# Kernel tuning notes

Hardware: AMD Instinct MI355X
Metric: run time of the kernel (lower is better)

Reference implementation:

```python
"""Hybrid decoder layer (Hymba-style parallel head groups) with adaLN conditioning.

One layer:
  mod = SiLU(c) @ W_ada + b_ada -> (shift1, scale1, gate1, shift2, scale2, gate2)
  h   = RMSNorm(x) * (1 + scale1) + shift1
  u   = h @ W_in  (single combined projection; columns split among head groups)
    conv group (1024 ch):  y_conv = B * causal_depthwise_conv3(C * H)
    NSA group (8 heads x 128, 2 kv heads): compressed / selected / sliding-window
        branches, each with its own K/V columns, combined by sigmoid gates
  x   = x + gate1 * ([RMSNorm(y_conv) | RMSNorm(y_nsa)] @ W_out)
  h   = RMSNorm(x) * (1 + scale2) + shift2
  x   = x + gate2 * (relu(h @ W1)^2 @ W2)
Output: RMSNorm(x).
Inputs: x (BATCH, SEQ, D_MODEL), c (BATCH, D_MODEL), per-layer weights stacked on a
leading DEPTH axis. Output: (BATCH, SEQ, D_MODEL).
"""
import jax, jax.numpy as jnp
from jax import lax
import numpy as np

D_MODEL = 2048
BATCH = 4
SEQ = 8192
DEPTH = 1

D_MIX = D_MODEL
D_CONV = D_MIX // 2
CONV_WIDTH = 3
N_HEADS = 8
HEAD_DIM = 128
D_ATTN = N_HEADS * HEAD_DIM
N_KV_HEADS = 2
GQA_GROUP = N_HEADS // N_KV_HEADS
D_KV = N_KV_HEADS * HEAD_DIM
N_BRANCH = 3
CMP_LEN = 32
CMP_STRIDE = 16
CMP_HIDDEN = 256
SLC_LEN = 64
N_SLC = 16
WINDOW = 512
Q_BLOCK = 128
ROPE_THETA = 10000.0
D_FF = 4 * D_MODEL
EPS = 1e-6
FORCE_BONUS = 1e4
D_IN = 3 * D_CONV + D_ATTN + 2 * N_BRANCH * D_KV + N_BRANCH * N_HEADS


def rms_norm(x, g):
    xf = x.astype(jnp.float32)
    y = xf * lax.rsqrt(jnp.mean(xf * xf, axis=-1, keepdims=True) + EPS)
    return (y * g.astype(jnp.float32)).astype(x.dtype)


def modulate(h, shift, scale):
    return h * (1 + scale[:, None, :]) + shift[:, None, :]


def rope_tables(seq):
    inv = ROPE_THETA ** (-jnp.arange(0, HEAD_DIM, 2, dtype=jnp.float32) / HEAD_DIM)
    ang = jnp.arange(seq, dtype=jnp.float32)[:, None] * inv[None, :]
    return jnp.cos(ang), jnp.sin(ang)


def apply_rope(x, cos, sin):
    xf = x.astype(jnp.float32)
    x1, x2 = jnp.split(xf, 2, axis=-1)
    c = cos[:, None, :]
    s = sin[:, None, :]
    return jnp.concatenate([x1 * c - x2 * s, x2 * c + x1 * s], axis=-1).astype(x.dtype)


def masked_softmax(s, mask):
    s = jnp.where(mask, s, jnp.finfo(jnp.float32).min)
    p = jax.nn.softmax(s, axis=-1)
    return jnp.where(mask, p, 0.0)


def split_points():
    sizes = [D_CONV, D_CONV, D_CONV, D_ATTN] + [D_KV] * (2 * N_BRANCH) + [N_BRANCH * N_HEADS]
    return [int(v) for v in np.cumsum(sizes)[:-1]]


def short_conv_mixer(u_b, u_c, u_h, conv_w, conv_b):
    v = u_c * u_h
    S = v.shape[1]
    vp = jnp.pad(v, ((0, 0), (CONV_WIDTH - 1, 0), (0, 0)))
    z = conv_b + sum(conv_w[k] * vp[:, k:k + S] for k in range(CONV_WIDTH))
    return u_b * z


def compress(kv, pe, w1, w2):
    S = kv.shape[2]
    n_cmp = (S - CMP_LEN) // CMP_STRIDE + 1
    idx = jnp.arange(n_cmp)[:, None] * CMP_STRIDE + jnp.arange(CMP_LEN)[None, :]
    blocks = kv[:, :, idx, :] + pe
    flat = blocks.reshape(blocks.shape[:3] + (CMP_LEN * HEAD_DIM,))
    return jax.nn.gelu(flat @ w1) @ w2


def nsa_attention(q, k_cmp, v_cmp, k_slc, v_slc, k_win, v_win, gates):
    B, _, S, _ = q.shape
    n_cmp = k_cmp.shape[2]
    n_slc = S // SLC_LEN
    top = min(N_SLC, n_slc)
    n_qb = S // Q_BLOCK
    scale = HEAD_DIM ** -0.5
    cmp_end = jnp.arange(n_cmp) * CMP_STRIDE + CMP_LEN - 1
    ci = jnp.arange(n_cmp)[:, None]
    sj = jnp.arange(n_slc)[None, :]
    cmp_to_slc = ((ci * CMP_STRIDE <= sj * SLC_LEN + SLC_LEN - 1)
                  & (ci * CMP_STRIDE + CMP_LEN - 1 >= sj * SLC_LEN)).astype(jnp.float32)
    k_blocks = k_slc.reshape(B, N_KV_HEADS, n_slc, SLC_LEN, HEAD_DIM)
    v_blocks = v_slc.reshape(B, N_KV_HEADS, n_slc, SLC_LEN, HEAD_DIM)
    pad = ((0, 0), (0, 0), (WINDOW, 0), (0, 0))
    k_wp = jnp.pad(k_win, pad)
    v_wp = jnp.pad(v_win, pad)
    bi = jnp.arange(B)[:, None, None, None]
    gi = jnp.arange(N_KV_HEADS)[None, :, None, None]
    blk_ids = jnp.arange(n_slc)[None, :]
    in_blk = jnp.arange(SLC_LEN)

    def one_block(qb):
        qs = qb * Q_BLOCK
        t = qs + jnp.arange(Q_BLOCK)
        qbk = lax.dynamic_slice_in_dim(q, qs, Q_BLOCK, axis=2).reshape(
            B, N_KV_HEADS, GQA_GROUP, Q_BLOCK, HEAD_DIM)
        s = jnp.einsum('bgrqd,bgnd->bgrqn', qbk, k_cmp).astype(jnp.float32) * scale
        p_cmp = masked_softmax(s, cmp_end[None, :] <= t[:, None])
        o_cmp = jnp.einsum('bgrqn,bgnd->bgrqd', p_cmp.astype(v_cmp.dtype), v_cmp)
        imp = jnp.einsum('bgrqn,nj->bgqj', p_cmp, cmp_to_slc)
        cur = (t // SLC_LEN)[:, None]
        valid = blk_ids * SLC_LEN <= t[:, None]
        forced = (blk_ids == 0) | (blk_ids == cur) | (blk_ids == cur - 1)
        score = jnp.where(valid, imp + jnp.where(forced, FORCE_BONUS, 0.0), -1.0)
        _, sel = lax.top_k(score, top)
        k_sel = k_blocks[bi, gi, sel].reshape(B, N_KV_HEADS, Q_BLOCK, top * SLC_LEN, HEAD_DIM)
        v_sel = v_blocks[bi, gi, sel].reshape(B, N_KV_HEADS, Q_BLOCK, top * SLC_LEN, HEAD_DIM)
        pos = (sel[..., None] * SLC_LEN + in_blk).reshape(B, N_KV_HEADS, Q_BLOCK, top * SLC_LEN)
        s = jnp.einsum('bgrqd,bgqkd->bgrqk', qbk, k_sel).astype(jnp.float32) * scale
        p = masked_softmax(s, (pos <= t[:, None])[:, :, None])
        o_slc = jnp.einsum('bgrqk,bgqkd->bgrqd', p.astype(v_sel.dtype), v_sel)
        kw = lax.dynamic_slice_in_dim(k_wp, qs, WINDOW + Q_BLOCK, axis=2)
        vw = lax.dynamic_slice_in_dim(v_wp, qs, WINDOW + Q_BLOCK, axis=2)
        kpos = (qs - WINDOW + jnp.arange(WINDOW + Q_BLOCK))[None, :]
        wmask = (kpos >= 0) & (kpos <= t[:, None]) & (kpos > t[:, None] - WINDOW)
        s = jnp.einsum('bgrqd,bgkd->bgrqk', qbk, kw).astype(jnp.float32) * scale
        p = masked_softmax(s, wmask)
        o_win = jnp.einsum('bgrqk,bgkd->bgrqd', p.astype(vw.dtype), vw)
        g = lax.dynamic_slice_in_dim(gates, qs, Q_BLOCK, axis=1).reshape(
            B, Q_BLOCK, N_KV_HEADS, GQA_GROUP, N_BRANCH).transpose(0, 2, 3, 1, 4)
        return g[..., 0:1] * o_cmp + g[..., 1:2] * o_slc + g[..., 2:3] * o_win

    out = lax.map(one_block, jnp.arange(n_qb))
    return out.transpose(1, 0, 4, 2, 3, 5).reshape(B, S, D_ATTN)


def setup_inputs(seed: int = 0) -> dict:
    key = jax.random.key(seed)
    ks = jax.random.split(key, 24)
    f32 = jnp.float32

    def nrm(k, shape, s):
        return jax.random.normal(k, shape, f32) * s

    L = DEPTH
    return {
        "x": nrm(ks[0], (BATCH, SEQ, D_MODEL), 1.0),
        "c": nrm(ks[1], (BATCH, D_MODEL), 1.0),
        "w_ada": nrm(ks[2], (L, D_MODEL, 6 * D_MODEL), 0.5 * D_MODEL ** -0.5),
        "b_ada": nrm(ks[3], (L, 6 * D_MODEL), 0.02),
        "norm1_g": 1.0 + nrm(ks[4], (L, D_MODEL), 0.02),
        "w_in": nrm(ks[5], (L, D_MODEL, D_IN), D_MODEL ** -0.5),
        "conv_w": nrm(ks[6], (L, CONV_WIDTH, D_CONV), CONV_WIDTH ** -0.5),
        "conv_b": nrm(ks[7], (L, D_CONV), 0.02),
        "cmp_pe_k": nrm(ks[8], (L, CMP_LEN, HEAD_DIM), 0.1),
        "cmp_pe_v": nrm(ks[9], (L, CMP_LEN, HEAD_DIM), 0.1),
        "cmp_w1_k": nrm(ks[10], (L, CMP_LEN * HEAD_DIM, CMP_HIDDEN), (CMP_LEN * HEAD_DIM) ** -0.5),
        "cmp_w2_k": nrm(ks[11], (L, CMP_HIDDEN, HEAD_DIM), CMP_HIDDEN ** -0.5),
        "cmp_w1_v": nrm(ks[12], (L, CMP_LEN * HEAD_DIM, CMP_HIDDEN), (CMP_LEN * HEAD_DIM) ** -0.5),
        "cmp_w2_v": nrm(ks[13], (L, CMP_HIDDEN, HEAD_DIM), CMP_HIDDEN ** -0.5),
        "gnorm_conv_g": 1.0 + nrm(ks[14], (L, D_CONV), 0.02),
        "gnorm_attn_g": 1.0 + nrm(ks[15], (L, D_ATTN), 0.02),
        "w_out": nrm(ks[16], (L, D_MIX, D_MODEL), D_MIX ** -0.5),
        "norm2_g": 1.0 + nrm(ks[17], (L, D_MODEL), 0.02),
        "w_ff1": nrm(ks[18], (L, D_MODEL, D_FF), D_MODEL ** -0.5),
        "w_ff2": nrm(ks[19], (L, D_FF, D_MODEL), D_FF ** -0.5),
        "normf_g": 1.0 + nrm(ks[20], (D_MODEL,), 0.02),
    }


def reference(x, c, w_ada, b_ada, norm1_g, w_in, conv_w, conv_b, cmp_pe_k, cmp_pe_v,
              cmp_w1_k, cmp_w2_k, cmp_w1_v, cmp_w2_v, gnorm_conv_g, gnorm_attn_g,
              w_out, norm2_g, w_ff1, w_ff2, normf_g):
    B, S, _ = x.shape
    cos, sin = rope_tables(S)
    mod_all = jnp.einsum('bd,ldm->lbm', jax.nn.silu(c), w_ada) + b_ada[:, None, :]
    cuts = split_points()

    def kv_heads(t, rope):
        t = t.reshape(B, S, N_KV_HEADS, HEAD_DIM)
        if rope:
            t = apply_rope(t, cos, sin)
        return t.transpose(0, 2, 1, 3)

    for l in range(DEPTH):
        sh1, sc1, g1, sh2, sc2, g2 = jnp.split(mod_all[l], 6, axis=-1)
        h = modulate(rms_norm(x, norm1_g[l]), sh1, sc1)
        u = h @ w_in[l]
        u_b, u_c, u_h, q, kc, vc, ksl, vsl, kwn, vwn, gl = jnp.split(u, cuts, axis=-1)
        y_conv = short_conv_mixer(u_b, u_c, u_h, conv_w[l], conv_b[l])
        q = apply_rope(q.reshape(B, S, N_HEADS, HEAD_DIM), cos, sin).transpose(0, 2, 1, 3)
        k_cmp = compress(kv_heads(kc, True), cmp_pe_k[l], cmp_w1_k[l], cmp_w2_k[l])
        v_cmp = compress(kv_heads(vc, False), cmp_pe_v[l], cmp_w1_v[l], cmp_w2_v[l])
        gates = jax.nn.sigmoid(gl.astype(jnp.float32)).astype(x.dtype).reshape(
            B, S, N_HEADS, N_BRANCH)
        y_attn = nsa_attention(q, k_cmp, v_cmp, kv_heads(ksl, True), kv_heads(vsl, False),
                               kv_heads(kwn, True), kv_heads(vwn, False), gates)
        mixed = jnp.concatenate([rms_norm(y_conv, gnorm_conv_g[l]),
                                 rms_norm(y_attn, gnorm_attn_g[l])], axis=-1)
        x = x + g1[:, None, :] * (mixed @ w_out[l])
        h = modulate(rms_norm(x, norm2_g[l]), sh2, sc2)
        x = x + g2[:, None, :] * (jnp.square(jax.nn.relu(h @ w_ff1[l])) @ w_ff2[l])
    return rms_norm(x, normf_g)
```

## Files before the change

kernel.hip:

```cpp
#include <hip/hip_runtime.h>
#include <hip/hip_cooperative_groups.h>
#include <cstdint>
#include <cstdio>
namespace cg = cooperative_groups;

#ifndef ONE_LAUNCH
#define ONE_LAUNCH 1
#endif
#ifndef FAST_ATTN
#define FAST_ATTN 1
#endif

#define LAS __attribute__((address_space(3)))
typedef _Float16 h16;
typedef _Float16 half8 __attribute__((ext_vector_type(8)));
typedef _Float16 half4 __attribute__((ext_vector_type(4)));
typedef _Float16 half2v __attribute__((ext_vector_type(2)));
typedef float f32x4 __attribute__((ext_vector_type(4)));
typedef float f32x2 __attribute__((ext_vector_type(2)));
typedef unsigned u32x4 __attribute__((ext_vector_type(4)));
typedef unsigned u32x2 __attribute__((ext_vector_type(2)));

constexpr int NB = 4, SEQ = 8192, NT = NB * SEQ, DM = 2048, DIN = 5656, DINP = 5888, DFF = 8192;
constexpr int OFF_UB = 0, OFF_UC = 1024, OFF_UH = 2048, OFF_Q = 3072, OFF_KC = 4096, OFF_VC = 4352, OFF_KS = 4608, OFF_VS = 4864,
              OFF_KW = 5120, OFF_VW = 5376, OFF_GL = 5632;
constexpr float EPS = 1e-6f;
constexpr int NTHR = 512;
constexpr int LDS_BYTES = 136 * 1024;

constexpr size_t WS_MOD   = 4096;
constexpr size_t WS_B1P   = WS_MOD + (size_t)4 * 12288 * 4;
constexpr size_t WS_WIN   = WS_B1P + (size_t)2 * 32 * 256 * 4;
constexpr size_t WS_WOUT  = WS_WIN + (size_t)DINP * DM * 2;
constexpr size_t WS_W1    = WS_WOUT + (size_t)DM * DM * 2;
constexpr size_t WS_W2    = WS_W1 + (size_t)DFF * DM * 2;
constexpr size_t WS_CW1K  = WS_W2 + (size_t)DFF * DM * 2;
constexpr size_t WS_CW1V  = WS_CW1K + (size_t)256 * 4096 * 2;
constexpr size_t WS_CW2K  = WS_CW1V + (size_t)256 * 4096 * 2;
constexpr size_t WS_CW2V  = WS_CW2K + (size_t)128 * 256 * 2;
constexpr size_t WS_KCMP  = WS_CW2V + (size_t)128 * 256 * 2;
constexpr size_t WS_VCMP  = WS_KCMP + (size_t)8 * 512 * 128 * 2;
constexpr size_t WS_H     = WS_VCMP + (size_t)8 * 512 * 128 * 2;
constexpr size_t WS_BIG   = WS_H + (size_t)NT * DM * 2;
constexpr size_t WS_U     = WS_BIG;
constexpr size_t WS_YACC  = WS_U + (size_t)NT * DINP * 2;
constexpr size_t WS_HID   = WS_BIG;
constexpr size_t WS_END   = WS_BIG + (size_t)NT * DFF * 2;
static_assert(WS_YACC + (size_t)NT * 1024 * 4 <= WS_END, "ws map");
static_assert(WS_END <= (size_t)1073741824, "ws map fits 4x largest tensor");
static_assert(WS_WIN % 256 == 0 && WS_H % 256 == 0 && WS_BIG % 256 == 0 && WS_YACC % 256 == 0, "alignment");

namespace pg8 {
constexpr int BM = 256, BK = 64, HALF = 128, HTB = HALF * BK * 2, STAGE_BYTES = 8 * HTB, NXCD = 8, WGM = 8;
__host__ __device__ __forceinline__ int lds_byte(int r, int c) { const int st = (r >> 4) * 2 + (c >> 5), rr = r & 15, cc = c & 31, ob = rr * 64 + cc * 2; return st * 1024 + (ob ^ (((ob >> 9) & 1) << 5)); }
__host__ __device__ __forceinline__ void stage_rc(int b, int& R, int& C) { const int st = b / 1024, sb = b % 1024, swz = sb ^ (((sb >> 9) & 1) << 5); R = (st >> 1) * 16 + swz / 64; C = (st & 1) * 32 + (swz % 64) / 2; }
__host__ __device__ __forceinline__ int perm32(int rho) { const int n = rho >> 4, i = rho & 15; return 8 * (i >> 2) + 4 * n + (i & 3); }

struct Unit { int pm, pn; };
struct Gemm { const h16* A; const h16* Bt; int M, N, K; };

struct StaticOrder {
    int nM, nN, nwg, G, c;
    __host__ __device__ void init(int M, int N, int G_, int c_) { nM = M / BM; nN = N / BM; nwg = nM * nN; G = G_; c = c_; }
    __host__ __device__ bool next(int i, Unit& u) const {
        const long L = (long)i * G + c; if (L >= nwg) return false;
        int wgid = (int)L; { const int q = nwg / NXCD, r = nwg % NXCD, xcd = wgid % NXCD, off = wgid / NXCD; wgid = (xcd < r ? xcd * (q + 1) : r * (q + 1) + (xcd - r) * q) + off; }
        const int nig = WGM * nN, gid = wgid / nig, fm = gid * WGM, gsz = (nM - fm) < WGM ? (nM - fm) : WGM;
        u.pm = fm + ((wgid % nig) % gsz); u.pn = (wgid % nig) / gsz; return true;
    }
    __device__ __forceinline__ void a_ready(const Unit&) const {}
    __device__ __forceinline__ void done(const Unit&) const {}
};

__device__ __forceinline__ unsigned pk_h2(float lo, float hi) { half2v v; v.x = (h16)lo; v.y = (h16)hi; return __builtin_bit_cast(unsigned, v); }

template <int ACT> struct EpiF16 {
    static constexpr bool PERM = true, AFTER_DRAIN = false;
    h16* O; int ldc;
    __device__ __forceinline__ void operator()(const f32x4 (&acc)[2][2][4][2], const Unit& u, int wr, int wc, int fr, int fq) const {
        const int row0 = u.pm * BM + wr * 64 + fr; const int col0 = u.pn * BM + wc * 32 + 8 * fq;
#pragma unroll
        for (int ai = 0; ai < 2; ++ai)
#pragma unroll
            for (int m = 0; m < 4; ++m) { h16* rowp = O + (size_t)(row0 + ai * HALF + m * 16) * ldc + col0;
#pragma unroll
                for (int bj = 0; bj < 2; ++bj) { f32x4 v0 = acc[ai][bj][m][0], v1 = acc[ai][bj][m][1];
                    if (ACT == 1) {
#pragma unroll
                        for (int j = 0; j < 4; ++j) { const float a = fmaxf(v0[j], 0.f), b = fmaxf(v1[j], 0.f); v0[j] = a * a; v1[j] = b * b; } }
                    u32x4 w; w.x = pk_h2(v0[0], v0[1]); w.y = pk_h2(v0[2], v0[3]); w.z = pk_h2(v1[0], v1[1]); w.w = pk_h2(v1[2], v1[3]);
                    *(u32x4*)(rowp + bj * HALF) = w; } }
    }
};
struct EpiRes {
    static constexpr bool PERM = false, AFTER_DRAIN = false;
    const float* base; float* out; const float* gate; int gate_ld;
    __device__ __forceinline__ void operator()(const f32x4 (&acc)[2][2][4][2], const Unit& u, int wr, int wc, int fr, int fq) const {
        const int row0 = u.pm * BM + wr * 64 + fr, col0 = u.pn * BM + wc * 32 + 4 * fq; const int b = (u.pm * BM) / SEQ;
        f32x4 gv[2][2];
#pragma unroll
        for (int bj = 0; bj < 2; ++bj)
#pragma unroll
            for (int n = 0; n < 2; ++n) gv[bj][n] = *(const f32x4*)(gate + (size_t)b * gate_ld + col0 + bj * HALF + n * 16);
#pragma unroll
        for (int ai = 0; ai < 2; ++ai)
#pragma unroll
            for (int m = 0; m < 4; ++m) { const size_t ro = (size_t)(row0 + ai * HALF + m * 16) * DM + col0;
#pragma unroll
                for (int bj = 0; bj < 2; ++bj)
#pragma unroll
                    for (int n = 0; n < 2; ++n) { const f32x4 bv = *(const f32x4*)(base + ro + bj * HALF + n * 16);
                        *(f32x4*)(out + ro + bj * HALF + n * 16) = bv + gv[bj][n] * acc[ai][bj][m][n]; } }
    }
};

template <class Epi, class Sched>
__device__ __forceinline__ void gemm_phase(LAS unsigned char* lds, const Gemm g, const Sched& S, const Epi& E) {
    const int tid = threadIdx.x, wid = __builtin_amdgcn_readfirstlane(tid >> 6), lane = tid & 63, wr = wid >> 2, wc = wid & 3, fr = lane & 15, fq = lane >> 4;
    const int K = g.K, nt = K / BK;
    unsigned voffA[2], voffB[2];
#pragma unroll
    for (int i = 0; i < 2; ++i) { int R, C; stage_rc(tid * 16 + i * 8192, R, C); const int Rb = Epi::PERM ? ((R & ~31) + perm32(R & 31)) : R;
        voffA[i] = (unsigned)(R * K + C) * 2u; voffB[i] = (unsigned)(Rb * K + C) * 2u; }
    const size_t kstep = (size_t)(BK * 2);
    const size_t hstep = (size_t)HALF * K * 2;
    const size_t tstep = 2 * hstep;
    const unsigned ldsw = (unsigned)wid * 1024u;
    const int aoff = lds_byte(wr * 64 + fr, fq * 8), boff = lds_byte(wc * 32 + fr, fq * 8);
#define PG8_SA(b, h) (((b) * 2 + (h)) * HTB)
#define PG8_SB(b, h) ((4 + (b) * 2 + (h)) * HTB)
#define PG8_STAGE(bufoff, gbase, voff) do { _Pragma("unroll") for (int _i = 0; _i < 2; ++_i) \
        __builtin_amdgcn_global_load_lds((const unsigned*)((const char*)(gbase) + (voff)[_i]), (LAS unsigned*)(lds + (bufoff) + ldsw + _i * 8192), 16, 0, 0); } while (0)
#define PG8_LDA(dst, b, h) do { _Pragma("unroll") for (int m = 0; m < 4; ++m) _Pragma("unroll") for (int k = 0; k < 2; ++k) dst[m][k] = *(const LAS half8*)(lds + PG8_SA(b, h) + aoff + m * 2048 + k * 1024); } while (0)
#define PG8_LDB(dst, b, h) do { _Pragma("unroll") for (int n = 0; n < 2; ++n) _Pragma("unroll") for (int k = 0; k < 2; ++k) dst[n][k] = *(const LAS half8*)(lds + PG8_SB(b, h) + boff + n * 2048 + k * 1024); } while (0)
#define PG8_MMA(ai, bj, At, Bt) do { __builtin_amdgcn_s_setprio(1); _Pragma("unroll") for (int m = 0; m < 4; ++m) _Pragma("unroll") for (int n = 0; n < 2; ++n) _Pragma("unroll") for (int k = 0; k < 2; ++k) \
        acc[ai][bj][m][n] = __builtin_amdgcn_mfma_f32_16x16x32_f16(Bt[n][k], At[m][k], acc[ai][bj][m][n], 0, 0, 0); __builtin_amdgcn_s_setprio(0); } while (0)
#define PG8_WAIT_V(n) asm volatile("s_waitcnt vmcnt(" #n ")" ::: "memory")
#define PG8_WAIT_L(n) asm volatile("s_waitcnt lgkmcnt(" #n ")" ::: "memory")
#define PG8_BAR __builtin_amdgcn_s_barrier()
#define PG8_SCHED __builtin_amdgcn_sched_barrier(0)
    Unit cur, nxt; int ui = 0;
    if (!S.next(0, cur)) return;
    f32x4 acc[2][2][4][2];
#pragma unroll
    for (int a = 0; a < 2; ++a)
#pragma unroll
        for (int b = 0; b < 2; ++b)
#pragma unroll
            for (int m = 0; m < 4; ++m)
#pragma unroll
                for (int n = 0; n < 2; ++n) acc[a][b][m][n] = (f32x4){0.f, 0.f, 0.f, 0.f};
    half8 At[4][2], B0[2][2], B1[2][2];
    const char* cA = (const char*)g.A + (size_t)cur.pm * tstep; const char* cB = (const char*)g.Bt + (size_t)cur.pn * tstep;
    S.a_ready(cur);
    PG8_STAGE(PG8_SB(0, 0), cB, voffB); PG8_STAGE(PG8_SA(0, 0), cA, voffA); PG8_STAGE(PG8_SB(0, 1), cB + hstep, voffB); PG8_STAGE(PG8_SA(0, 1), cA + hstep, voffA);
    if (wr == 1) PG8_BAR;
    PG8_WAIT_V(4); PG8_BAR;
    PG8_STAGE(PG8_SB(1, 0), cB + kstep, voffB); PG8_STAGE(PG8_SA(1, 0), cA + kstep, voffA); PG8_STAGE(PG8_SB(1, 1), cB + hstep + kstep, voffB);
    PG8_WAIT_V(6); PG8_BAR;
    for (;;) {
        const bool has_next = S.next(ui + 1, nxt);
        const char* nA = has_next ? (const char*)g.A + (size_t)nxt.pm * tstep : cA; const char* nB = has_next ? (const char*)g.Bt + (size_t)nxt.pn * tstep : cB;
        for (int t = 0; t < nt; t += 2) {
            const bool last = (t == nt - 2);
            const char* a1 = cA + (size_t)(t + 1) * kstep;
            const char* a2 = last ? nA : cA + (size_t)(t + 2) * kstep; const char* b2 = last ? nB : cB + (size_t)(t + 2) * kstep;
            const char* a3 = a2 + kstep; const char* b3 = b2 + kstep;
            if (last && has_next) S.a_ready(nxt);
            PG8_LDB(B0, 0, 0); PG8_SCHED; PG8_LDA(At, 0, 0); PG8_STAGE(PG8_SA(1, 1), a1 + hstep, voffA);
            PG8_WAIT_L(8); PG8_BAR; PG8_WAIT_L(0); PG8_MMA(0, 0, At, B0); PG8_BAR; PG8_SCHED;
            PG8_LDB(B1, 0, 1); PG8_STAGE(PG8_SB(0, 0), b2, voffB);
            PG8_BAR; PG8_WAIT_L(0); PG8_MMA(0, 1, At, B1); PG8_BAR;
            PG8_LDA(At, 0, 1); PG8_STAGE(PG8_SA(0, 0), a2, voffA);
            PG8_BAR; PG8_WAIT_L(0); PG8_MMA(1, 0, At, B0); PG8_BAR; PG8_SCHED;
            PG8_STAGE(PG8_SB(0, 1), b2 + hstep, voffB);
            PG8_WAIT_V(6); PG8_BAR; PG8_MMA(1, 1, At, B1); PG8_BAR;
            PG8_LDB(B0, 1, 0); PG8_SCHED; PG8_LDA(At, 1, 0); PG8_STAGE(PG8_SA(0, 1), a2 + hstep, voffA);
            PG8_WAIT_L(8); PG8_BAR; PG8_WAIT_L(0); PG8_MMA(0, 0, At, B0); PG8_BAR; PG8_SCHED;
            PG8_LDB(B1, 1, 1); PG8_STAGE(PG8_SB(1, 0), b3, voffB);
            PG8_BAR; PG8_WAIT_L(0); PG8_MMA(0, 1, At, B1); PG8_BAR;
            PG8_LDA(At, 1, 1); PG8_STAGE(PG8_SA(1, 0), a3, voffA);
            PG8_BAR; PG8_WAIT_L(0); PG8_MMA(1, 0, At, B0); PG8_BAR; PG8_SCHED;
            PG8_STAGE(PG8_SB(1, 1), b3 + hstep, voffB);
            PG8_WAIT_V(6); PG8_BAR; PG8_MMA(1, 1, At, B1); PG8_BAR;
        }
        E(acc, cur, wr, wc, fr, fq); S.done(cur);
        if (!has_next) break;
#pragma unroll
        for (int a = 0; a < 2; ++a)
#pragma unroll
            for (int b = 0; b < 2; ++b)
#pragma unroll
                for (int m = 0; m < 4; ++m)
#pragma unroll
                    for (int n = 0; n < 2; ++n) acc[a][b][m][n] = (f32x4){0.f, 0.f, 0.f, 0.f};
        cur = nxt; cA = nA; cB = nB; ++ui;
    }
    PG8_WAIT_V(0);
    if (wr == 0) PG8_BAR;
    PG8_BAR;
#undef PG8_SA
#undef PG8_SB
#undef PG8_STAGE
#undef PG8_LDA
#undef PG8_LDB
#undef PG8_MMA
#undef PG8_WAIT_V
#undef PG8_WAIT_L
#undef PG8_BAR
#undef PG8_SCHED
}
}

__device__ __forceinline__ float wave_sum(float v) {
#pragma unroll
    for (int o = 1; o < 64; o <<= 1) v += __shfl_xor(v, o);
    return v;
}
__device__ __forceinline__ float wave_max(float v) {
#pragma unroll
    for (int o = 1; o < 64; o <<= 1) v = fmaxf(v, __shfl_xor(v, o));
    return v;
}
__device__ __forceinline__ float bcast_lane(float v, int j) { return __builtin_bit_cast(float, __builtin_amdgcn_readlane(__builtin_bit_cast(int, v), j)); }

struct Ptrs {
    const float* in[21]; float* out; unsigned char* ws;
};

constexpr int P0_ADA = 192, P0_B1 = 64;
constexpr int P0_TWIN = 32 * 92, P0_TWOUT = 32 * 32, P0_TW1 = 32 * 128, P0_TW2 = 128 * 32, P0_TC1 = 64 * 4, P0_TC2 = 4 * 2;
constexpr int P0_OFF_B1 = P0_ADA, P0_OFF_TWIN = P0_OFF_B1 + P0_B1, P0_OFF_TWOUT = P0_OFF_TWIN + P0_TWIN, P0_OFF_TW1 = P0_OFF_TWOUT + P0_TWOUT,
              P0_OFF_TW2 = P0_OFF_TW1 + P0_TW1, P0_OFF_TC1K = P0_OFF_TW2 + P0_TW2, P0_OFF_TC1V = P0_OFF_TC1K + P0_TC1, P0_OFF_TC2K = P0_OFF_TC1V + P0_TC1,
              P0_OFF_TC2V = P0_OFF_TC2K + P0_TC2, P0_ITEMS = P0_OFF_TC2V + P0_TC2;

__device__ __forceinline__ void transpose_tile(const float* __restrict__ W, int K, int N, h16* __restrict__ Wt, int item, LAS float* scr, int tid) {
    const int nkt = K / 64; const int kt = item % nkt, ntl = item / nkt;
    { const int r = tid >> 4, c4 = tid & 15;
#pragma unroll
      for (int i = 0; i < 2; ++i) { const int k = kt * 64 + r + 32 * i, n = ntl * 64 + 4 * c4;
          f32x4 v = (f32x4){0.f, 0.f, 0.f, 0.f}; if (n < N) v = *(const f32x4*)(W + (size_t)k * N + n);
#pragma unroll
          for (int j = 0; j < 4; ++j) scr[(r + 32 * i) * 65 + 4 * c4 + j] = v[j]; } }
    __syncthreads();
    { const int n = tid >> 3, kc = tid & 7; half8 o;
#pragma unroll
      for (int j = 0; j < 8; ++j) o[j] = (h16)scr[(8 * kc + j) * 65 + n];
      *(half8*)(Wt + (size_t)(ntl * 64 + n) * K + kt * 64 + 8 * kc) = o; }
    __syncthreads();
}

__device__ __forceinline__ void p0_prologue(const Ptrs& P, LAS unsigned char* lds, int G, int bid) {
    const int tid = threadIdx.x;
    LAS float* scr = (LAS float*)lds;
    unsigned char* ws = P.ws;
    for (int it = bid; it < P0_ITEMS; it += G) {
        if (it < P0_ADA) {
            LAS float* sc = scr;
            LAS float* red = scr + 8192;
            const float* c = P.in[1];
            for (int i = tid; i < 8192; i += NTHR) { const float v = c[i]; sc[i] = v / (1.f + __expf(-v)); }
            __syncthreads();
            const int cl = tid & 15, kg = tid >> 4;
            f32x4 a0 = {0, 0, 0, 0}, a1 = a0, a2 = a0, a3 = a0;
            const float* W = P.in[2] + 64 * it + 4 * cl;
#pragma unroll 4
            for (int k = kg; k < 2048; k += 32) { const f32x4 w = *(const f32x4*)(W + (size_t)k * 12288);
                a0 += sc[k] * w; a1 += sc[2048 + k] * w; a2 += sc[4096 + k] * w; a3 += sc[6144 + k] * w; }
#pragma unroll
            for (int j = 0; j < 4; ++j) { red[(kg * 4 + 0) * 64 + 4 * cl + j] = a0[j]; red[(kg * 4 + 1) * 64 + 4 * cl + j] = a1[j];
                red[(kg * 4 + 2) * 64 + 4 * cl + j] = a2[j]; red[(kg * 4 + 3) * 64 + 4 * cl + j] = a3[j]; }
            __syncthreads();
            if (tid < 256) { const int b = tid >> 6, col = tid & 63; float s = 0.f;
                for (int q = 0; q < 32; ++q) s += red[(q * 4 + b) * 64 + col];
                ((float*)(ws + WS_MOD))[b * 12288 + 64 * it + col] = s + P.in[3][64 * it + col]; }
            __syncthreads();
        } else if (it < P0_OFF_TWIN) {
            const int q = it - P0_OFF_B1, kv = q >> 5, part = q & 31;
            const float* pe = P.in[8 + kv]; const float* W1 = P.in[kv ? 12 : 10];
            const int col = tid & 255, kh = tid >> 8; float s = 0.f;
            for (int k = 128 * part + 64 * kh; k < 128 * part + 64 * kh + 64; ++k) s += pe[k] * W1[(size_t)k * 256 + col];
            scr[tid] = s; __syncthreads();
            if (tid < 256) ((float*)(ws + WS_B1P))[(kv * 32 + part) * 256 + tid] = scr[tid] + scr[tid + 256];
            __syncthreads();
        } else if (it < P0_OFF_TWOUT) transpose_tile(P.in[5], DM, DIN, (h16*)(ws + WS_WIN), it - P0_OFF_TWIN, scr, tid);
        else if (it < P0_OFF_TW1)     transpose_tile(P.in[16], DM, DM, (h16*)(ws + WS_WOUT), it - P0_OFF_TWOUT, scr, tid);
        else if (it < P0_OFF_TW2)     transpose_tile(P.in[18], DM, DFF, (h16*)(ws + WS_W1), it - P0_OFF_TW1, scr, tid);
        else if (it < P0_OFF_TC1K)    transpose_tile(P.in[19], DFF, DM, (h16*)(ws + WS_W2), it - P0_OFF_TW2, scr, tid);
        else if (it < P0_OFF_TC1V)    transpose_tile(P.in[10], 4096, 256, (h16*)(ws + WS_CW1K), it - P0_OFF_TC1K, scr, tid);
        else if (it < P0_OFF_TC2K)    transpose_tile(P.in[12], 4096, 256, (h16*)(ws + WS_CW1V), it - P0_OFF_TC1V, scr, tid);
        else if (it < P0_OFF_TC2V)    transpose_tile(P.in[11], 256, 128, (h16*)(ws + WS_CW2K), it - P0_OFF_TC2K, scr, tid);
        else                          transpose_tile(P.in[13], 256, 128, (h16*)(ws + WS_CW2V), it - P0_OFF_TC2V, scr, tid);
    }
}

__device__ __forceinline__ void norm_mod_rows(const float* __restrict__ X, const float* __restrict__ gw, const float* __restrict__ mod, int sh_off, int sc_off,
                                              h16* __restrict__ H, int G, int bid) {
    const int lane = threadIdx.x & 63, wave = threadIdx.x >> 6;
    for (int r = bid * 8 + wave; r < NT; r += G * 8) {
        const int b = r >> 13; const float* xr = X + (size_t)r * DM; f32x4 v[8]; float ss = 0.f;
#pragma unroll
        for (int i = 0; i < 8; ++i) { v[i] = *(const f32x4*)(xr + 4 * (lane + 64 * i)); ss += v[i][0] * v[i][0] + v[i][1] * v[i][1] + v[i][2] * v[i][2] + v[i][3] * v[i][3]; }
        ss = wave_sum(ss); const float rstd = rsqrtf(ss * (1.f / DM) + EPS);
        const float* mb = mod + (size_t)b * 12288;
#pragma unroll
        for (int i = 0; i < 8; ++i) { const int c = 4 * (lane + 64 * i);
            const f32x4 g = *(const f32x4*)(gw + c), sh = *(const f32x4*)(mb + sh_off + c), sc = *(const f32x4*)(mb + sc_off + c);
            const f32x4 o = (v[i] * rstd) * g * (1.f + sc) + sh;
            u32x2 w; w.x = pg8::pk_h2(o[0], o[1]); w.y = pg8::pk_h2(o[2], o[3]);
            *(u32x2*)(H + (size_t)r * DM + c) = w; }
    }
}
__device__ __forceinline__ void final_norm_rows(float* __restrict__ X, const float* __restrict__ gw, int G, int bid) {
    const int lane = threadIdx.x & 63, wave = threadIdx.x >> 6;
    for (int r = bid * 8 + wave; r < NT; r += G * 8) {
        float* xr = X + (size_t)r * DM; f32x4 v[8]; float ss = 0.f;
#pragma unroll
        for (int i = 0; i < 8; ++i) { v[i] = *(const f32x4*)(xr + 4 * (lane + 64 * i)); ss += v[i][0] * v[i][0] + v[i][1] * v[i][1] + v[i][2] * v[i][2] + v[i][3] * v[i][3]; }
        ss = wave_sum(ss); const float rstd = rsqrtf(ss * (1.f / DM) + EPS);
#pragma unroll
        for (int i = 0; i < 8; ++i) { const int c = 4 * (lane + 64 * i); const f32x4 g = *(const f32x4*)(gw + c); *(f32x4*)(xr + c) = (v[i] * rstd) * g; }
    }
}

__device__ __forceinline__ void post_u_rows(const Ptrs& P, int G, int bid) {
    const int lane = threadIdx.x & 63, wave = threadIdx.x >> 6;
    h16* U = (h16*)(P.ws + WS_U); h16* MIX = (h16*)(P.ws + WS_H);
    const float* cw = P.in[6]; const float* cb = P.in[7]; const float* gcv = P.in[14];
    const float inv = (float)exp2(-(double)lane * (13.287712379549449 / 64.0));
    for (int r = bid * 8 + wave; r < NT; r += G * 8) {
        const int pos = r & (SEQ - 1); h16* u = U + (size_t)r * DINP;
        const float ang = (float)pos * inv;
        double rev = (double)ang * 0.15915494309189535; rev -= __builtin_rint(rev);
        const float rf = (float)rev; const float cs = __builtin_amdgcn_cosf(rf), sn = __builtin_amdgcn_sinf(rf);
#pragma unroll
        for (int hd = 0; hd < 14; ++hd) {
            const int base = hd < 8 ? OFF_Q + 128 * hd : (hd < 10 ? OFF_KC + 128 * (hd - 8) : (hd < 12 ? OFF_KS + 128 * (hd - 10) : OFF_KW + 128 * (hd - 12)));
            const float x1 = (float)u[base + lane], x2 = (float)u[base + 64 + lane];
            u[base + lane] = (h16)(x1 * cs - x2 * sn); u[base + 64 + lane] = (h16)(x2 * cs + x1 * sn);
        }
        float y[16]; float ss = 0.f;
#pragma unroll
        for (int hf = 0; hf < 2; ++hf) {
            const int ch = 512 * hf + 8 * lane;
            const half8 ub = *(const half8*)(u + OFF_UB + ch), c0 = *(const half8*)(u + OFF_UC + ch), h0 = *(const half8*)(u + OFF_UH + ch);
            half8 c1 = c0 * (h16)0, h1 = c1, c2 = c1, h2 = c1;
            if (pos >= 1) { c1 = *(const half8*)(u - DINP + OFF_UC + ch); h1 = *(const half8*)(u - DINP + OFF_UH + ch); }
            if (pos >= 2) { c2 = *(const half8*)(u - 2 * DINP + OFF_UC + ch); h2 = *(const half8*)(u - 2 * DINP + OFF_UH + ch); }
#pragma unroll
            for (int j = 0; j < 8; ++j) {
                const float v0 = (float)c0[j] * (float)h0[j], v1 = (float)c1[j] * (float)h1[j], v2 = (float)c2[j] * (float)h2[j];
                const float z = cb[ch + j] + cw[ch + j] * v2 + cw[1024 + ch + j] * v1 + cw[2048 + ch + j] * v0;
                const float yy = (float)ub[j] * z; y[8 * hf + j] = yy; ss += yy * yy; }
        }
        ss = wave_sum(ss); const float rstd = rsqrtf(ss * (1.f / 1024.f) + EPS);
#pragma unroll
        for (int hf = 0; hf < 2; ++hf) { const int ch = 512 * hf + 8 * lane; half8 o;
#pragma unroll
            for (int j = 0; j < 8; ++j) o[j] = (h16)(y[8 * hf + j] * rstd * gcv[ch + j]);
            *(half8*)(MIX + (size_t)r * DM + ch) = o; }
    }
}

__device__ __forceinline__ float gelu_tanh(float x) {
    const float z = 0.7978845608028654f * (x + 0.044715f * x * x * x);
    const float e = __expf(2.f * z);
    const float th = 1.f - 2.f / (e + 1.f);
    return 0.5f * x * (1.f + th);
}
__device__ __forceinline__ void compress_phase(const Ptrs& P, LAS unsigned char* lds, int G, int bid) {
    const int tid = threadIdx.x, lane = tid & 63, w = tid >> 6, fr = lane & 15, fq = lane >> 4;
    const h16* U = (const h16*)(P.ws + WS_U);
    LAS h16* hid = (LAS h16*)lds;
    for (int unit = bid; unit < 256; unit += G) {
        const int kv = unit >> 7, bg = (unit >> 4) & 7, nb = unit & 15, b = bg >> 1, g = bg & 1, n0 = nb * 32;
        const h16* W1t = (const h16*)(P.ws + (kv ? WS_CW1V : WS_CW1K));
        const h16* W2t = (const h16*)(P.ws + (kv ? WS_CW2V : WS_CW2K));
        const float* b1p = (const float*)(P.ws + WS_B1P) + kv * 32 * 256;
        h16* OUT = (h16*)(P.ws + (kv ? WS_VCMP : WS_KCMP)) + (size_t)bg * 512 * 128;
        const int coff = (kv ? OFF_VC : OFF_KC) + g * 128;
        f32x4 acc[2][2];
#pragma unroll
        for (int i = 0; i < 2; ++i)
#pragma unroll
            for (int j = 0; j < 2; ++j) acc[i][j] = (f32x4){0.f, 0.f, 0.f, 0.f};
        for (int pos = 0; pos < 32; ++pos) {
#pragma unroll
            for (int ks = 0; ks < 4; ++ks) {
                half8 a[2], bb[2];
#pragma unroll
                for (int mt = 0; mt < 2; ++mt) { const int tok = 16 * (n0 + 16 * mt + fr) + pos;
                    half8 z;
#pragma unroll
                    for (int j = 0; j < 8; ++j) z[j] = (h16)0.f;
                    a[mt] = tok < SEQ ? *(const half8*)(U + (size_t)(b * SEQ + tok) * DINP + coff + 32 * ks + 8 * fq) : z; }
#pragma unroll
                for (int nt = 0; nt < 2; ++nt) bb[nt] = *(const half8*)(W1t + (size_t)(32 * w + 16 * nt + fr) * 4096 + pos * 128 + 32 * ks + 8 * fq);
#pragma unroll
                for (int mt = 0; mt < 2; ++mt)
#pragma unroll
                    for (int nt = 0; nt < 2; ++nt) acc[mt][nt] = __builtin_amdgcn_mfma_f32_16x16x32_f16(a[mt], bb[nt], acc[mt][nt], 0, 0, 0);
            }
        }
#pragma unroll
        for (int nt = 0; nt < 2; ++nt) { const int col = 32 * w + 16 * nt + fr; float bias = 0.f;
            for (int q = 0; q < 32; ++q) bias += b1p[q * 256 + col];
#pragma unroll
            for (int mt = 0; mt < 2; ++mt)
#pragma unroll
                for (int j = 0; j < 4; ++j) hid[(16 * mt + 4 * fq + j) * 264 + col] = (h16)gelu_tanh(acc[mt][nt][j] + bias); }
        __syncthreads();
        f32x4 acc2[2]; acc2[0] = (f32x4){0.f, 0.f, 0.f, 0.f}; acc2[1] = acc2[0];
#pragma unroll
        for (int ks = 0; ks < 8; ++ks) {
            const half8 bb = *(const half8*)(W2t + (size_t)(16 * w + fr) * 256 + 32 * ks + 8 * fq);
#pragma unroll
            for (int mt = 0; mt < 2; ++mt) { const half8 a = *(const LAS half8*)(hid + (16 * mt + fr) * 264 + 32 * ks + 8 * fq);
                acc2[mt] = __builtin_amdgcn_mfma_f32_16x16x32_f16(a, bb, acc2[mt], 0, 0, 0); }
        }
#pragma unroll
        for (int mt = 0; mt < 2; ++mt)
#pragma unroll
            for (int j = 0; j < 4; ++j) OUT[(size_t)(n0 + 16 * mt + 4 * fq + j) * 128 + 16 * w + fr] = (h16)acc2[mt][j];
        __syncthreads();
    }
}

__device__ __forceinline__ void dot4(const h16* __restrict__ kp, const LAS float* qf, float (&s)[4]) {
    s[0] = s[1] = s[2] = s[3] = 0.f;
#pragma unroll 4
    for (int c = 0; c < 16; ++c) { const half8 kk = *(const half8*)(kp + 8 * c);
#pragma unroll
        for (int j = 0; j < 8; ++j) { const float kf = (float)kk[j];
            s[0] += qf[8 * c + j] * kf; s[1] += qf[128 + 8 * c + j] * kf; s[2] += qf[256 + 8 * c + j] * kf; s[3] += qf[384 + 8 * c + j] * kf; } }
}
__device__ __forceinline__ void attn_simple(const Ptrs& P, LAS unsigned char* lds, int G, int bid) {
    const int lane = threadIdx.x & 63, wave = threadIdx.x >> 6;
    const h16* U = (const h16*)(P.ws + WS_U); float* Y = (float*)(P.ws + WS_YACC);
    LAS float* qf = (LAS float*)lds + wave * 1280;
    LAS float* pbar = qf + 512;
    LAS float* impv = pbar + 512;
    const float scale = 0.08838834764831845f;
    for (int wu = bid * 8 + wave; wu < NB * 2 * SEQ; wu += G * 8) {
        const int b = wu >> 14, g = (wu >> 13) & 1, t = wu & (SEQ - 1);
        const size_t row = (size_t)b * SEQ + t; const h16* urow = U + row * DINP;
#pragma unroll
        for (int hh = 0; hh < 4; ++hh) { const half2v q2 = *(const half2v*)(urow + OFF_Q + (4 * g + hh) * 128 + 2 * lane); qf[hh * 128 + 2 * lane] = (float)q2.x; qf[hh * 128 + 2 * lane + 1] = (float)q2.y; }
        float gt[4][3];
#pragma unroll
        for (int hh = 0; hh < 4; ++hh)
#pragma unroll
            for (int br = 0; br < 3; ++br) { const float x = (float)urow[OFF_GL + (4 * g + hh) * 3 + br]; gt[hh][br] = 1.f / (1.f + __expf(-x)); }
        f32x2 y[4];
#pragma unroll
        for (int hh = 0; hh < 4; ++hh) y[hh] = (f32x2){0.f, 0.f};
        const int nvalid = t >= 31 ? ((t - 31) >> 4) + 1 : 0;
        const h16* KC = (const h16*)(P.ws + WS_KCMP) + (size_t)(b * 2 + g) * 512 * 128;
        const h16* VC = (const h16*)(P.ws + WS_VCMP) + (size_t)(b * 2 + g) * 512 * 128;
        {
            float p[8][4];
#pragma unroll
            for (int c = 0; c < 8; ++c) { const int n = 64 * c + lane; float s[4] = {0.f, 0.f, 0.f, 0.f};
                if (64 * c < nvalid) dot4(KC + (size_t)n * 128, qf, s);
#pragma unroll
                for (int hh = 0; hh < 4; ++hh) p[c][hh] = n < nvalid ? s[hh] * scale : -3.0e38f; }
#pragma unroll
            for (int hh = 0; hh < 4; ++hh) { float m = -3.0e38f;
#pragma unroll
                for (int c = 0; c < 8; ++c) m = fmaxf(m, p[c][hh]);
                m = wave_max(m); float l = 0.f;
#pragma unroll
                for (int c = 0; c < 8; ++c) { const int n = 64 * c + lane; const float e = n < nvalid ? __expf(p[c][hh] - m) : 0.f; p[c][hh] = e; l += e; }
                l = wave_sum(l); const float il = l > 0.f ? 1.f / l : 0.f;
#pragma unroll
                for (int c = 0; c < 8; ++c) p[c][hh] *= il; }
#pragma unroll
            for (int c = 0; c < 8; ++c) pbar[64 * c + lane] = (p[c][0] + p[c][1]) + (p[c][2] + p[c][3]);
            f32x2 o[4];
#pragma unroll
            for (int hh = 0; hh < 4; ++hh) o[hh] = (f32x2){0.f, 0.f};
#pragma unroll
            for (int c = 0; c < 8; ++c) {
                if (64 * c < nvalid) { const int je = (nvalid - 64 * c) < 64 ? (nvalid - 64 * c) : 64;
                    for (int j = 0; j < je; ++j) { const half2v v2 = *(const half2v*)(VC + (size_t)(64 * c + j) * 128 + 2 * lane); const f32x2 vf = {(float)v2.x, (float)v2.y};
#pragma unroll
                        for (int hh = 0; hh < 4; ++hh) o[hh] += bcast_lane(p[c][hh], j) * vf; } } }
#pragma unroll
            for (int hh = 0; hh < 4; ++hh) y[hh] += gt[hh][0] * o[hh];
        }
        unsigned long long sel_lo, sel_hi;
        {
            const int cur = t >> 6;
            float sc2[2];
#pragma unroll
            for (int q = 0; q < 2; ++q) { const int j = lane + 64 * q; float im = 0.f;
#pragma unroll
                for (int d = -1; d <= 3; ++d) { const int n = 4 * j + d; if (n >= 0 && n < 512) im += pbar[n]; }
                const bool valid = 64 * j <= t; const bool forced = (j == 0) || (j == cur) || (j == cur - 1);
                sc2[q] = valid ? im + (forced ? 1.0e4f : 0.f) : -1.f; impv[j] = sc2[q]; }
            int rk0 = 0, rk1 = 0;
            for (int j = 0; j < 128; ++j) { const float v = impv[j];
                rk0 += (v > sc2[0] || (v == sc2[0] && j < lane)) ? 1 : 0;
                rk1 += (v > sc2[1] || (v == sc2[1] && j < lane + 64)) ? 1 : 0; }
            sel_lo = __ballot(rk0 < 16 && 64 * lane <= t);
            sel_hi = __ballot(rk1 < 16 && 64 * (lane + 64) <= t);
        }
#pragma unroll 1
        for (int br = 1; br < 3; ++br) {
            const h16* KB = U + (size_t)b * SEQ * DINP + (br == 1 ? OFF_KS : OFF_KW) + g * 128;
            const h16* VB = U + (size_t)b * SEQ * DINP + (br == 1 ? OFF_VS : OFF_VW) + g * 128;
            float m[4], l[4]; f32x2 o[4];
#pragma unroll
            for (int hh = 0; hh < 4; ++hh) { m[hh] = -1.0e30f; l[hh] = 0.f; o[hh] = (f32x2){0.f, 0.f}; }
            const int nchunk = br == 1 ? 128 : 8; const int wstart = t - 511;
#pragma unroll 1
            for (int ci = 0; ci < nchunk; ++ci) {
                int p0;
                if (br == 1) { const bool on = ci < 64 ? ((sel_lo >> ci) & 1ull) : ((sel_hi >> (ci - 64)) & 1ull); if (!on) continue; p0 = 64 * ci; }
                else { p0 = wstart + 64 * ci; if (p0 + 63 < 0) continue; }
                const int pos = p0 + lane; const bool valid = pos >= 0 && pos <= t;
                float s[4] = {0.f, 0.f, 0.f, 0.f};
                if (valid) dot4(KB + (size_t)pos * DINP, qf, s);
                float pr[4];
#pragma unroll
                for (int hh = 0; hh < 4; ++hh) { const float sv = valid ? s[hh] * scale : -3.0e38f; const float mb = wave_max(sv); const float mn = fmaxf(m[hh], mb);
                    const float al = __expf(m[hh] - mn); const float e = valid ? __expf(sv - mn) : 0.f; pr[hh] = e;
                    l[hh] = l[hh] * al + wave_sum(e); o[hh] *= al; m[hh] = mn; }
                const int j0 = p0 < 0 ? -p0 : 0; const int je = (t - p0) < 63 ? (t - p0) : 63;
                for (int j = j0; j <= je; ++j) { const half2v v2 = *(const half2v*)(VB + (size_t)(p0 + j) * DINP + 2 * lane); const f32x2 vf = {(float)v2.x, (float)v2.y};
#pragma unroll
                    for (int hh = 0; hh < 4; ++hh) o[hh] += bcast_lane(pr[hh], j) * vf; }
            }
#pragma unroll
            for (int hh = 0; hh < 4; ++hh) y[hh] += (gt[hh][br] / l[hh]) * o[hh];
        }
#pragma unroll
        for (int hh = 0; hh < 4; ++hh) *(f32x2*)(Y + row * 1024 + (4 * g + hh) * 128 + 2 * lane) = y[hh];
    }
}


typedef short s16x4 __attribute__((ext_vector_type(4)));
typedef short s16x8 __attribute__((ext_vector_type(8)));
__device__ __forceinline__ void af_qk(const LAS unsigned char* kbuf, const half8 (&qf)[2][4], f32x4 (&s)[2][4], bool a0, bool a1, int fr, int fq) {
#pragma unroll
    for (int kt = 0; kt < 4; ++kt) {
        s[0][kt] = (f32x4){0.f, 0.f, 0.f, 0.f}; s[1][kt] = (f32x4){0.f, 0.f, 0.f, 0.f};
#pragma unroll
        for (int ks = 0; ks < 4; ++ks) { const half8 kf = *(const LAS half8*)(kbuf + (16 * kt + fr) * 272 + ks * 64 + fq * 16);
            if (a0) s[0][kt] = __builtin_amdgcn_mfma_f32_16x16x32_f16(kf, qf[0][ks], s[0][kt], 0, 0, 0);
            if (a1) s[1][kt] = __builtin_amdgcn_mfma_f32_16x16x32_f16(kf, qf[1][ks], s[1][kt], 0, 0, 0); }
    }
}
__device__ __forceinline__ void af_pv(const LAS unsigned char* vbuf, const half8 (&pf)[2][2], f32x4 (&o)[2][8], bool a0, bool a1, int fr, int fq) {
    typedef short v4i16_t __attribute__((ext_vector_type(4)));
#pragma unroll
    for (int kp = 0; kp < 2; ++kp)
#pragma unroll
        for (int dt = 0; dt < 8; ++dt) {
            const LAS unsigned char* ad = vbuf + (32 * kp + 4 * fq + (fr >> 2)) * 288 + (16 * dt + 4 * (fr & 3)) * 2;
            const s16x4 lo = __builtin_amdgcn_ds_read_tr16_b64_v4i16((LAS v4i16_t*)ad);
            const s16x4 hi = __builtin_amdgcn_ds_read_tr16_b64_v4i16((LAS v4i16_t*)(ad + 16 * 288));
            s16x8 v8; v8[0] = lo[0]; v8[1] = lo[1]; v8[2] = lo[2]; v8[3] = lo[3]; v8[4] = hi[0]; v8[5] = hi[1]; v8[6] = hi[2]; v8[7] = hi[3];
            const half8 vf = __builtin_bit_cast(half8, v8);
            if (a0) o[0][dt] = __builtin_amdgcn_mfma_f32_16x16x32_f16(vf, pf[0][kp], o[0][dt], 0, 0, 0);
            if (a1) o[1][dt] = __builtin_amdgcn_mfma_f32_16x16x32_f16(vf, pf[1][kp], o[1][dt], 0, 0, 0);
        }
}
__device__ __forceinline__ void af_maskz(f32x4 (&s)[4], int mbase, int mstep, int fq, int hi, int lo, float SC) {
#pragma unroll
    for (int kt = 0; kt < 4; ++kt)
#pragma unroll
        for (int jj = 0; jj < 4; ++jj) { const int met = mbase + mstep * (16 * kt + 4 * fq + jj); s[kt][jj] = (met <= hi && met > lo) ? s[kt][jj] * SC : -1.0e30f; }
}
__device__ __forceinline__ float af_colmax(const f32x4 (&s)[4]) {
    float v = -1.0e30f;
#pragma unroll
    for (int kt = 0; kt < 4; ++kt) v = fmaxf(v, fmaxf(fmaxf(s[kt][0], s[kt][1]), fmaxf(s[kt][2], s[kt][3])));
    v = fmaxf(v, __shfl_xor(v, 16)); v = fmaxf(v, __shfl_xor(v, 32)); return v;
}
__device__ __forceinline__ void af_pack(const f32x4 (&s)[4], half8 (&pf)[2]) {
#pragma unroll
    for (int kp = 0; kp < 2; ++kp) { half8 h;
#pragma unroll
        for (int jj = 0; jj < 4; ++jj) { h[jj] = (h16)s[2 * kp][jj]; h[4 + jj] = (h16)s[2 * kp + 1][jj]; }
        pf[kp] = h; }
}
__device__ __forceinline__ void af_online(f32x4 (&s)[4], float& m, float& l, f32x4 (&o)[8], half8 (&pf)[2]) {
    const float mn = fmaxf(m, af_colmax(s)); const float al = __builtin_amdgcn_exp2f(m - mn); m = mn; float ps = 0.f;
#pragma unroll
    for (int kt = 0; kt < 4; ++kt)
#pragma unroll
        for (int jj = 0; jj < 4; ++jj) { const float p = s[kt][jj] > -1.0e29f ? __builtin_amdgcn_exp2f(s[kt][jj] - mn) : 0.f; s[kt][jj] = p; ps += p; }
    l = l * al + ps;
#pragma unroll
    for (int dt = 0; dt < 8; ++dt) o[dt] *= al;
    af_pack(s, pf);
}
__device__ __forceinline__ void af_write(float* Y, size_t row, int colbase, const f32x4 (&o)[8], float sc, bool accumulate) {
#pragma unroll
    for (int dt = 0; dt < 8; ++dt) { float* p = Y + row * 1024 + colbase + 16 * dt; f32x4 v = o[dt] * sc; if (accumulate) v += *(const f32x4*)p; *(f32x4*)p = v; }
}
__device__ __forceinline__ float af_sigmoid(float x) { return 1.f / (1.f + __expf(-x)); }

#define AF_LOAD(kb_, vb_, gs_, r0_, needv_) do { _Pragma("unroll") for (int _c = 0; _c < 2; ++_c) { const int _id = tid + 512 * _c, _row = _id >> 4, _ch = _id & 15; \
      const size_t _o = (size_t)((r0_) + _row) * (gs_) + _ch * 8; tk[_c] = *(const u32x4*)((kb_) + _o); if (needv_) tv[_c] = *(const u32x4*)((vb_) + _o); } } while (0)
#define AF_STORE(buf_, needv_) do { _Pragma("unroll") for (int _c = 0; _c < 2; ++_c) { const int _id = tid + 512 * _c, _row = _id >> 4, _ch = _id & 15; \
      *(LAS u32x4*)(KT + (buf_) * 17408 + _row * 272 + _ch * 16) = tk[_c]; if (needv_) *(LAS u32x4*)(VT + (buf_) * 18432 + _row * 288 + _ch * 16) = tv[_c]; } } while (0)

__device__ __forceinline__ void attn_fast(const Ptrs& P, LAS unsigned char* lds, int G, int bid) {
    const int tid = threadIdx.x, lane = tid & 63, w = __builtin_amdgcn_readfirstlane(tid >> 6), fr = lane & 15, fq = lane >> 4, qi = fr >> 2, hh = fr & 3;
    LAS unsigned char* KT = lds;
    LAS unsigned char* VT = lds + 34816;
    LAS float* IMP = (LAS float*)(lds + 34816 + 36864) + w * (8 * 132);
    LAS unsigned* SELM = (LAS unsigned*)(lds + 34816 + 36864 + 33792);
    const h16* U = (const h16*)(P.ws + WS_U); float* Y = (float*)(P.ws + WS_YACC);
    const float SC = 0.08838834764831845f * 1.4426950408889634f;
    const int NEGBIG = -(1 << 30);
    for (int pr = bid; pr < 256; pr += G) {
#pragma unroll 1
      for (int hf = 0; hf < 2; ++hf) {
        const int b = pr >> 6, qb = hf ? 127 - (pr & 63) : (pr & 63);
#pragma unroll 1
        for (int g = 0; g < 2; ++g) {
            int tq[2]; tq[0] = 64 * qb + 8 * w + qi; tq[1] = tq[0] + 4;
            const h16* Ub = U + (size_t)b * SEQ * DINP;
            half8 qf[2][4];
#pragma unroll
            for (int ct = 0; ct < 2; ++ct)
#pragma unroll
                for (int ks = 0; ks < 4; ++ks) qf[ct][ks] = *(const half8*)(Ub + (size_t)tq[ct] * DINP + OFF_Q + (4 * g + hh) * 128 + 32 * ks + 8 * fq);
            for (int i = lane; i < 8 * 132; i += 64) IMP[i] = 0.f;
            u32x4 tk[2], tv[2];
            f32x4 s[2][4];
            const int colbase = (4 * g + hh) * 128 + 4 * fq;
            const h16* KC = (const h16*)(P.ws + WS_KCMP) + (size_t)(b * 2 + g) * 512 * 128;
            const h16* VC = (const h16*)(P.ws + WS_VCMP) + (size_t)(b * 2 + g) * 512 * 128;
            const int ntc = ((4 * qb + 2) >> 6) + 1;
            float m[2], l[2];
            m[0] = m[1] = -1.0e30f; l[0] = l[1] = 0.f;
            AF_LOAD(KC, VC, 128, 0, false); AF_STORE(0, false); __syncthreads();
#pragma unroll 1
            for (int T = 0; T < ntc; ++T) {
                if (T + 1 < ntc) AF_LOAD(KC, VC, 128, 64 * (T + 1), false);
                af_qk(KT + (T & 1) * 17408, qf, s, true, true, fr, fq);
#pragma unroll
                for (int ct = 0; ct < 2; ++ct) { af_maskz(s[ct], 1024 * T + 31, 16, fq, tq[ct], NEGBIG, SC);
                    const float mn = fmaxf(m[ct], af_colmax(s[ct])); const float al = __builtin_amdgcn_exp2f(m[ct] - mn); m[ct] = mn; float ps = 0.f;
#pragma unroll
                    for (int kt = 0; kt < 4; ++kt)
#pragma unroll
                        for (int jj = 0; jj < 4; ++jj) ps += s[ct][kt][jj] > -1.0e29f ? __builtin_amdgcn_exp2f(s[ct][kt][jj] - mn) : 0.f;
                    l[ct] = l[ct] * al + ps; }
                if (T + 1 < ntc) AF_STORE((T + 1) & 1, false);
                __syncthreads();
            }
            float il[2];
#pragma unroll
            for (int ct = 0; ct < 2; ++ct) { float lt = l[ct]; lt += __shfl_xor(lt, 16); lt += __shfl_xor(lt, 32); il[ct] = lt > 0.f ? 1.f / lt : 0.f; }
            f32x4 o[2][8];
#pragma unroll
            for (int ct = 0; ct < 2; ++ct)
#pragma unroll
                for (int dt = 0; dt < 8; ++dt) o[ct][dt] = (f32x4){0.f, 0.f, 0.f, 0.f};
            AF_LOAD(KC, VC, 128, 0, true); AF_STORE(0, true); __syncthreads();
#pragma unroll 1
            for (int T = 0; T < ntc; ++T) {
                if (T + 1 < ntc) AF_LOAD(KC, VC, 128, 64 * (T + 1), true);
                af_qk(KT + (T & 1) * 17408, qf, s, true, true, fr, fq);
                half8 pf[2][2];
#pragma unroll
                for (int ct = 0; ct < 2; ++ct) { af_maskz(s[ct], 1024 * T + 31, 16, fq, tq[ct], NEGBIG, SC);
#pragma unroll
                    for (int kt = 0; kt < 4; ++kt) {
#pragma unroll
                        for (int jj = 0; jj < 4; ++jj) s[ct][kt][jj] = s[ct][kt][jj] > -1.0e29f ? __builtin_amdgcn_exp2f(s[ct][kt][jj] - m[ct]) * il[ct] : 0.f;
                        float s4 = (s[ct][kt][0] + s[ct][kt][1]) + (s[ct][kt][2] + s[ct][kt][3]), s3 = s[ct][kt][3];
                        s4 += __shfl_xor(s4, 1); s4 += __shfl_xor(s4, 2); s3 += __shfl_xor(s3, 1); s3 += __shfl_xor(s3, 2);
                        if (hh == 0) { LAS float* ip = IMP + (4 * ct + qi) * 132 + 16 * T + 4 * kt + fq;
                            __hip_atomic_fetch_add(ip, s4, __ATOMIC_RELAXED, __HIP_MEMORY_SCOPE_WORKGROUP);
                            __hip_atomic_fetch_add(ip + 1, s3, __ATOMIC_RELAXED, __HIP_MEMORY_SCOPE_WORKGROUP); }
                    }
                    af_pack(s[ct], pf[ct]); }
                af_pv(VT + (T & 1) * 18432, pf, o, true, true, fr, fq);
                if (T + 1 < ntc) AF_STORE((T + 1) & 1, true);
                __syncthreads();
            }
#pragma unroll
            for (int ct = 0; ct < 2; ++ct) { const size_t row = (size_t)b * SEQ + tq[ct];
                const float g0 = af_sigmoid((float)U[row * DINP + OFF_GL + (4 * g + hh) * 3 + 0]);
                af_write(Y, row, colbase, o[ct], g0, false); }
            __syncthreads();
#pragma unroll 1
            for (int ql = 0; ql < 8; ++ql) {
                LAS float* rowp = IMP + ql * 132;
                float sc0, sc1;
                { const int j = lane; const bool valid = j <= qb, forced = (j == 0) || (j == qb) || (j == qb - 1); const float v = rowp[j]; sc0 = valid ? v + (forced ? 1.0e4f : 0.f) : -1.f; rowp[j] = sc0; }
                { const int j = lane + 64; const bool valid = j <= qb, forced = (j == 0) || (j == qb) || (j == qb - 1); const float v = rowp[j]; sc1 = valid ? v + (forced ? 1.0e4f : 0.f) : -1.f; rowp[j] = sc1; }
                int r0 = 0, r1 = 0;
                for (int j = 0; j <= qb; ++j) { const float v = rowp[j];
                    r0 += (v > sc0 || (v == sc0 && j < lane)) ? 1 : 0; r1 += (v > sc1 || (v == sc1 && j < lane + 64)) ? 1 : 0; }
                const unsigned long long blo = __ballot(r0 < 16 && lane <= qb), bhi = __ballot(r1 < 16 && lane + 64 <= qb);
                if (lane == 0) { LAS unsigned* sp = SELM + (8 * w + ql) * 4; sp[0] = (unsigned)blo; sp[1] = (unsigned)(blo >> 32); sp[2] = (unsigned)bhi; sp[3] = (unsigned)(bhi >> 32); }
            }
            __syncthreads();
#pragma unroll 1
            for (int br = 1; br < 3; ++br) {
                const h16* KB = Ub + (br == 1 ? OFF_KS : OFF_KW) + g * 128;
                const h16* VB = Ub + (br == 1 ? OFF_VS : OFF_VW) + g * 128;
                const int j_lo = br == 1 ? 0 : (qb >= 8 ? qb - 8 : 0);
                m[0] = m[1] = -1.0e30f; l[0] = l[1] = 0.f;
#pragma unroll
                for (int ct = 0; ct < 2; ++ct)
#pragma unroll
                    for (int dt = 0; dt < 8; ++dt) o[ct][dt] = (f32x4){0.f, 0.f, 0.f, 0.f};
                AF_LOAD(KB, VB, DINP, 64 * j_lo, true); AF_STORE(0, true); __syncthreads();
#pragma unroll 1
                for (int j = j_lo; j <= qb; ++j) {
                    const int bufi = (j - j_lo) & 1;
                    if (j + 1 <= qb) AF_LOAD(KB, VB, DINP, 64 * (j + 1), true);
                    int hi[2], lo[2]; bool act[2];
#pragma unroll
                    for (int ct = 0; ct < 2; ++ct) {
                        if (br == 1) { const unsigned wd = SELM[(8 * w + 4 * ct + qi) * 4 + (j >> 5)]; const bool bit = (wd >> (j & 31)) & 1u;
                            act[ct] = __ballot(bit) != 0ull; hi[ct] = bit ? tq[ct] : -1; lo[ct] = NEGBIG; }
                        else { act[ct] = true; hi[ct] = tq[ct]; lo[ct] = tq[ct] - 512; }
                    }
                    if (act[0] || act[1]) {
                        af_qk(KT + bufi * 17408, qf, s, act[0], act[1], fr, fq);
                        half8 pf[2][2];
#pragma unroll
                        for (int ct = 0; ct < 2; ++ct) {
                            if (act[ct]) { af_maskz(s[ct], 64 * j, 1, fq, hi[ct], lo[ct], SC); af_online(s[ct], m[ct], l[ct], o[ct], pf[ct]); }
                            else { pf[ct][0] = qf[ct][0]; pf[ct][1] = qf[ct][0]; }
                        }
                        af_pv(VT + bufi * 18432, pf, o, act[0], act[1], fr, fq);
                    }
                    if (j + 1 <= qb) AF_STORE(bufi ^ 1, true);
                    __syncthreads();
                }
#pragma unroll
                for (int ct = 0; ct < 2; ++ct) { const size_t row = (size_t)b * SEQ + tq[ct];
                    float lt = l[ct]; lt += __shfl_xor(lt, 16); lt += __shfl_xor(lt, 32);
                    const float gg = af_sigmoid((float)U[row * DINP + OFF_GL + (4 * g + hh) * 3 + br]);
                    af_write(Y, row, colbase, o[ct], lt > 0.f ? gg / lt : 0.f, true); }
            }
        }
      }
    }
}

__device__ __forceinline__ void attn_norm_rows(const Ptrs& P, int G, int bid) {
    const int lane = threadIdx.x & 63, wave = threadIdx.x >> 6;
    const float* Y = (const float*)(P.ws + WS_YACC); h16* MIX = (h16*)(P.ws + WS_H); const float* gw = P.in[15];
    for (int r = bid * 8 + wave; r < NT; r += G * 8) {
        f32x4 v[4]; float ss = 0.f;
#pragma unroll
        for (int i = 0; i < 4; ++i) { v[i] = *(const f32x4*)(Y + (size_t)r * 1024 + 4 * (lane + 64 * i)); ss += v[i][0] * v[i][0] + v[i][1] * v[i][1] + v[i][2] * v[i][2] + v[i][3] * v[i][3]; }
        ss = wave_sum(ss); const float rstd = rsqrtf(ss * (1.f / 1024.f) + EPS);
#pragma unroll
        for (int i = 0; i < 4; ++i) { const int c = 4 * (lane + 64 * i); const f32x4 g = *(const f32x4*)(gw + c); const f32x4 o = v[i] * rstd * g;
            u32x2 w; w.x = pg8::pk_h2(o[0], o[1]); w.y = pg8::pk_h2(o[2], o[3]);
            *(u32x2*)(MIX + (size_t)r * DM + 1024 + c) = w; }
    }
}

constexpr int NPHASE = 12;
struct Args { Ptrs p; int ph_lo, ph_hi; };

__global__ void __launch_bounds__(NTHR, 2) mega(Args args) {
    extern __shared__ __attribute__((aligned(16))) unsigned char lds_raw[];
    LAS unsigned char* lds = (LAS unsigned char*)lds_raw;
    const Ptrs& P = args.p;
    const int G = gridDim.x, bid = blockIdx.x;
    unsigned char* ws = P.ws;
    const float* mod = (const float*)(ws + WS_MOD);
    const int lo = args.ph_lo, hi = args.ph_hi;
#define PHASE_BEGIN(n) if (lo <= (n) && (n) < hi) {
#define PHASE_END(n) if ((n) + 1 < hi) { cg::this_grid().sync(); } }
    PHASE_BEGIN(0) p0_prologue(P, lds, G, bid); PHASE_END(0)
    PHASE_BEGIN(1) norm_mod_rows(P.in[0], P.in[4], mod, 0, 2048, (h16*)(ws + WS_H), G, bid); PHASE_END(1)
    PHASE_BEGIN(2) { pg8::Gemm g{(const h16*)(ws + WS_H), (const h16*)(ws + WS_WIN), NT, DINP, DM}; pg8::StaticOrder S; S.init(NT, DINP, G, bid);
                  pg8::EpiF16<0> E{(h16*)(ws + WS_U), DINP}; pg8::gemm_phase(lds, g, S, E); } PHASE_END(2)
    PHASE_BEGIN(3) post_u_rows(P, G, bid); PHASE_END(3)
    PHASE_BEGIN(4) compress_phase(P, lds, G, bid); PHASE_END(4)
#if FAST_ATTN
    PHASE_BEGIN(5) attn_fast(P, lds, G, bid); PHASE_END(5)
#else
    PHASE_BEGIN(5) PHASE_END(5)
#endif
    PHASE_BEGIN(6) attn_norm_rows(P, G, bid); PHASE_END(6)
    PHASE_BEGIN(7) { pg8::Gemm g{(const h16*)(ws + WS_H), (const h16*)(ws + WS_WOUT), NT, DM, DM}; pg8::StaticOrder S; S.init(NT, DM, G, bid);
                  pg8::EpiRes E{P.in[0], P.out, mod + 2 * 2048, 12288}; pg8::gemm_phase(lds, g, S, E); } PHASE_END(7)
    PHASE_BEGIN(8) norm_mod_rows(P.out, P.in[17], mod, 3 * 2048, 4 * 2048, (h16*)(ws + WS_H), G, bid); PHASE_END(8)
    PHASE_BEGIN(9) { pg8::Gemm g{(const h16*)(ws + WS_H), (const h16*)(ws + WS_W1), NT, DFF, DM}; pg8::StaticOrder S; S.init(NT, DFF, G, bid);
                  pg8::EpiF16<1> E{(h16*)(ws + WS_HID), DFF}; pg8::gemm_phase(lds, g, S, E); } PHASE_END(9)
    PHASE_BEGIN(10) { pg8::Gemm g{(const h16*)(ws + WS_HID), (const h16*)(ws + WS_W2), NT, DM, DFF}; pg8::StaticOrder S; S.init(NT, DM, G, bid);
                   pg8::EpiRes E{P.out, P.out, mod + 5 * 2048, 12288}; pg8::gemm_phase(lds, g, S, E); } PHASE_END(10)
    PHASE_BEGIN(11) final_norm_rows(P.out, P.in[20], G, bid); PHASE_END(11)
}

__global__ void __launch_bounds__(NTHR, 2) attn_simple_kernel(Args args) {
    extern __shared__ __attribute__((aligned(16))) unsigned char lds_raw[];
    attn_simple(args.p, (LAS unsigned char*)lds_raw, gridDim.x, blockIdx.x);
}

extern "C" void kernel_launch(void* const* d_in, const int* in_sizes, int n_in, void* d_out, int out_size, void* d_ws, size_t ws_size, hipStream_t stream) {
    static int grid = 0;
    if (grid == 0) {
        if (n_in != 21 || out_size != NT * DM || ws_size < WS_END) { fprintf(stderr, "kernel_launch: unexpected shapes (n_in %d out %d ws %zu need %zu)\n", n_in, out_size, ws_size, (size_t)WS_END); grid = -1; return; }
        int dev = 0, cus = 0, per_cu = 0;
        hipGetDevice(&dev); hipDeviceGetAttribute(&cus, hipDeviceAttributeMultiprocessorCount, dev);
        if (hipFuncSetAttribute((const void*)mega, hipFuncAttributeMaxDynamicSharedMemorySize, LDS_BYTES) != hipSuccess) { fprintf(stderr, "kernel_launch: hipFuncSetAttribute failed\n"); grid = -1; return; }
        if (hipOccupancyMaxActiveBlocksPerMultiprocessor(&per_cu, (const void*)mega, NTHR, LDS_BYTES) != hipSuccess || per_cu < 1) { fprintf(stderr, "kernel_launch: occupancy query says %d\n", per_cu); per_cu = 1; }
        (void)hipGetLastError();
        grid = cus * 1;
        fprintf(stderr, "kernel_launch: cus %d per_cu %d grid %d\n", cus, per_cu, grid);
    }
    if (grid < 0) return;
    Args a{};
    for (int i = 0; i < 21; ++i) a.p.in[i] = (const float*)d_in[i];
    a.p.out = (float*)d_out; a.p.ws = (unsigned char*)d_ws;
#if ONE_LAUNCH == 1
    a.ph_lo = 0; a.ph_hi = NPHASE;
    void* kargs[] = {&a};
    hipError_t e = hipLaunchCooperativeKernel((const void*)mega, dim3(grid), dim3(NTHR), kargs, LDS_BYTES, stream);
    if (e != hipSuccess) fprintf(stderr, "cooperative launch failed: %s (grid %d)\n", hipGetErrorString(e), grid);
#elif ONE_LAUNCH == 3
    {
        void* kargs[] = {&a};
        a.ph_lo = 0; a.ph_hi = 5;
        hipError_t e = hipLaunchCooperativeKernel((const void*)mega, dim3(grid), dim3(NTHR), kargs, LDS_BYTES, stream);
        if (e != hipSuccess) fprintf(stderr, "cooperative launch A failed: %s (grid %d)\n", hipGetErrorString(e), grid);
        hipLaunchKernelGGL(attn_simple_kernel, dim3(grid * 4), dim3(NTHR), 48 * 1024, stream, a);
        a.ph_lo = 6; a.ph_hi = NPHASE;
        e = hipLaunchCooperativeKernel((const void*)mega, dim3(grid), dim3(NTHR), kargs, LDS_BYTES, stream);
        if (e != hipSuccess) fprintf(stderr, "cooperative launch B failed: %s (grid %d)\n", hipGetErrorString(e), grid);
    }
#else
    for (int ph = 0; ph < NPHASE; ++ph) {
        a.ph_lo = ph; a.ph_hi = ph + 1;
        if (ph == 5) hipLaunchKernelGGL(attn_simple_kernel, dim3(grid * 4), dim3(NTHR), 48 * 1024, stream, a);
        else hipLaunchKernelGGL(mega, dim3(grid), dim3(NTHR), LDS_BYTES, stream, a);
    }
#endif
}
```

Measured before the change: 5.081 ms.

## Add XCD-hierarchical grid barrier, fuse attn norm, pipeline attention and compress loops

Replaces the cooperative-groups grid sync with a custom two-level barrier (per-XCD counter then a top-level counter) when the grid is 256 blocks, and zeroes the barrier area with a memset before each launch. The attention-output RMSNorm is folded into the attention phase, which removes one phase and one grid barrier. The attention inner loops are restructured with templated active flags, swizzled LDS addressing, double-buffered register fragments and a cheaper online softmax that skips the output rescale when the max does not change. The RoPE, compress-MLP and weight-transpose code paths are also vectorised or software-pipelined. The custom barrier adds a spin-timeout path and depends on correct XCC id reads.

Result: faster. 4.601 ms (-9.4%).

```diff
diff --git a/kernel.hip b/kernel.hip
--- a/kernel.hip
+++ b/kernel.hip
@@ -28,7 +28,9 @@
 constexpr int NTHR = 512;
 constexpr int LDS_BYTES = 136 * 1024;
 
-constexpr size_t WS_MOD   = 4096;
+constexpr size_t WS_BAR   = 0;
+constexpr size_t WS_BAR_BYTES = 16384;
+constexpr size_t WS_MOD   = 16384;
 constexpr size_t WS_B1P   = WS_MOD + (size_t)4 * 12288 * 4;
 constexpr size_t WS_WIN   = WS_B1P + (size_t)2 * 32 * 256 * 4;
 constexpr size_t WS_WOUT  = WS_WIN + (size_t)DINP * DM * 2;
@@ -229,24 +231,27 @@
 };
 
 constexpr int P0_ADA = 192, P0_B1 = 64;
-constexpr int P0_TWIN = 32 * 92, P0_TWOUT = 32 * 32, P0_TW1 = 32 * 128, P0_TW2 = 128 * 32, P0_TC1 = 64 * 4, P0_TC2 = 4 * 2;
+constexpr int P0_TWIN = 32 * 23, P0_TWOUT = 32 * 8, P0_TW1 = 32 * 32, P0_TW2 = 128 * 8, P0_TC1 = 64 * 1, P0_TC2 = 4 * 1;
 constexpr int P0_OFF_B1 = P0_ADA, P0_OFF_TWIN = P0_OFF_B1 + P0_B1, P0_OFF_TWOUT = P0_OFF_TWIN + P0_TWIN, P0_OFF_TW1 = P0_OFF_TWOUT + P0_TWOUT,
               P0_OFF_TW2 = P0_OFF_TW1 + P0_TW1, P0_OFF_TC1K = P0_OFF_TW2 + P0_TW2, P0_OFF_TC1V = P0_OFF_TC1K + P0_TC1, P0_OFF_TC2K = P0_OFF_TC1V + P0_TC1,
               P0_OFF_TC2V = P0_OFF_TC2K + P0_TC2, P0_ITEMS = P0_OFF_TC2V + P0_TC2;
 
-__device__ __forceinline__ void transpose_tile(const float* __restrict__ W, int K, int N, h16* __restrict__ Wt, int item, LAS float* scr, int tid) {
+__device__ __forceinline__ void transpose_tile(const float* __restrict__ W, int K, int N, int Nout, h16* __restrict__ Wt, int item, LAS float* scr, int tid) {
     const int nkt = K / 64; const int kt = item % nkt, ntl = item / nkt;
-    { const int r = tid >> 4, c4 = tid & 15;
-#pragma unroll
-      for (int i = 0; i < 2; ++i) { const int k = kt * 64 + r + 32 * i, n = ntl * 64 + 4 * c4;
-          f32x4 v = (f32x4){0.f, 0.f, 0.f, 0.f}; if (n < N) v = *(const f32x4*)(W + (size_t)k * N + n);
-#pragma unroll
-          for (int j = 0; j < 4; ++j) scr[(r + 32 * i) * 65 + 4 * c4 + j] = v[j]; } }
+    { const int c4 = tid & 63, r = tid >> 6; f32x4 v[8];
+#pragma unroll
+      for (int i = 0; i < 8; ++i) { const int k = kt * 64 + r + 8 * i, n = ntl * 256 + 4 * c4;
+          v[i] = (f32x4){0.f, 0.f, 0.f, 0.f}; if (n < N) v[i] = *(const f32x4*)(W + (size_t)k * N + n); }
+#pragma unroll
+      for (int i = 0; i < 8; ++i) *(LAS f32x4*)(scr + (r + 8 * i) * 260 + 4 * c4) = v[i]; }
     __syncthreads();
-    { const int n = tid >> 3, kc = tid & 7; half8 o;
-#pragma unroll
-      for (int j = 0; j < 8; ++j) o[j] = (h16)scr[(8 * kc + j) * 65 + n];
-      *(half8*)(Wt + (size_t)(ntl * 64 + n) * K + kt * 64 + 8 * kc) = o; }
+    { const int n = tid >> 1, hf = tid & 1;
+      if (ntl * 256 + n < Nout) {
+#pragma unroll
+          for (int q = 0; q < 4; ++q) { half8 o;
+#pragma unroll
+              for (int j = 0; j < 8; ++j) o[j] = (h16)scr[(32 * hf + 8 * q + j) * 260 + n];
+              *(half8*)(Wt + (size_t)(ntl * 256 + n) * K + kt * 64 + 32 * hf + 8 * q) = o; } } }
     __syncthreads();
 }
 
@@ -283,14 +288,14 @@
             scr[tid] = s; __syncthreads();
             if (tid < 256) ((float*)(ws + WS_B1P))[(kv * 32 + part) * 256 + tid] = scr[tid] + scr[tid + 256];
             __syncthreads();
-        } else if (it < P0_OFF_TWOUT) transpose_tile(P.in[5], DM, DIN, (h16*)(ws + WS_WIN), it - P0_OFF_TWIN, scr, tid);
-        else if (it < P0_OFF_TW1)     transpose_tile(P.in[16], DM, DM, (h16*)(ws + WS_WOUT), it - P0_OFF_TWOUT, scr, tid);
-        else if (it < P0_OFF_TW2)     transpose_tile(P.in[18], DM, DFF, (h16*)(ws + WS_W1), it - P0_OFF_TW1, scr, tid);
-        else if (it < P0_OFF_TC1K)    transpose_tile(P.in[19], DFF, DM, (h16*)(ws + WS_W2), it - P0_OFF_TW2, scr, tid);
-        else if (it < P0_OFF_TC1V)    transpose_tile(P.in[10], 4096, 256, (h16*)(ws + WS_CW1K), it - P0_OFF_TC1K, scr, tid);
-        else if (it < P0_OFF_TC2K)    transpose_tile(P.in[12], 4096, 256, (h16*)(ws + WS_CW1V), it - P0_OFF_TC1V, scr, tid);
-        else if (it < P0_OFF_TC2V)    transpose_tile(P.in[11], 256, 128, (h16*)(ws + WS_CW2K), it - P0_OFF_TC2K, scr, tid);
-        else                          transpose_tile(P.in[13], 256, 128, (h16*)(ws + WS_CW2V), it - P0_OFF_TC2V, scr, tid);
+        } else if (it < P0_OFF_TWOUT) transpose_tile(P.in[5], DM, DIN, DINP, (h16*)(ws + WS_WIN), it - P0_OFF_TWIN, scr, tid);
+        else if (it < P0_OFF_TW1)     transpose_tile(P.in[16], DM, DM, DM, (h16*)(ws + WS_WOUT), it - P0_OFF_TWOUT, scr, tid);
+        else if (it < P0_OFF_TW2)     transpose_tile(P.in[18], DM, DFF, DFF, (h16*)(ws + WS_W1), it - P0_OFF_TW1, scr, tid);
+        else if (it < P0_OFF_TC1K)    transpose_tile(P.in[19], DFF, DM, DM, (h16*)(ws + WS_W2), it - P0_OFF_TW2, scr, tid);
+        else if (it < P0_OFF_TC1V)    transpose_tile(P.in[10], 4096, 256, 256, (h16*)(ws + WS_CW1K), it - P0_OFF_TC1K, scr, tid);
+        else if (it < P0_OFF_TC2K)    transpose_tile(P.in[12], 4096, 256, 256, (h16*)(ws + WS_CW1V), it - P0_OFF_TC1V, scr, tid);
+        else if (it < P0_OFF_TC2V)    transpose_tile(P.in[11], 256, 128, 128, (h16*)(ws + WS_CW2K), it - P0_OFF_TC2K, scr, tid);
+        else                          transpose_tile(P.in[13], 256, 128, 128, (h16*)(ws + WS_CW2V), it - P0_OFF_TC2V, scr, tid);
     }
 }
 
@@ -327,17 +332,25 @@
     const int lane = threadIdx.x & 63, wave = threadIdx.x >> 6;
     h16* U = (h16*)(P.ws + WS_U); h16* MIX = (h16*)(P.ws + WS_H);
     const float* cw = P.in[6]; const float* cb = P.in[7]; const float* gcv = P.in[14];
-    const float inv = (float)exp2(-(double)lane * (13.287712379549449 / 64.0));
+    const int hsel = lane >> 3, c8 = lane & 7;
+    float inv[8];
+#pragma unroll
+    for (int e = 0; e < 8; ++e) inv[e] = (float)exp2(-(double)(8 * c8 + e) * (13.287712379549449 / 64.0));
     for (int r = bid * 8 + wave; r < NT; r += G * 8) {
         const int pos = r & (SEQ - 1); h16* u = U + (size_t)r * DINP;
-        const float ang = (float)pos * inv;
-        double rev = (double)ang * 0.15915494309189535; rev -= __builtin_rint(rev);
-        const float rf = (float)rev; const float cs = __builtin_amdgcn_cosf(rf), sn = __builtin_amdgcn_sinf(rf);
-#pragma unroll
-        for (int hd = 0; hd < 14; ++hd) {
-            const int base = hd < 8 ? OFF_Q + 128 * hd : (hd < 10 ? OFF_KC + 128 * (hd - 8) : (hd < 12 ? OFF_KS + 128 * (hd - 10) : OFF_KW + 128 * (hd - 12)));
-            const float x1 = (float)u[base + lane], x2 = (float)u[base + 64 + lane];
-            u[base + lane] = (h16)(x1 * cs - x2 * sn); u[base + 64 + lane] = (h16)(x2 * cs + x1 * sn);
+        float cs[8], sn[8];
+#pragma unroll
+        for (int e = 0; e < 8; ++e) { const float ang = (float)pos * inv[e];
+            double rev = (double)ang * 0.15915494309189535; rev -= __builtin_rint(rev);
+            const float rf = (float)rev; cs[e] = __builtin_amdgcn_cosf(rf); sn[e] = __builtin_amdgcn_sinf(rf); }
+#pragma unroll
+        for (int rd = 0; rd < 2; ++rd) {
+            const int base = rd == 0 ? OFF_Q + 128 * hsel : (hsel < 2 ? OFF_KC + 128 * hsel : (hsel < 4 ? OFF_KS + 128 * (hsel - 2) : OFF_KW + 128 * (hsel - 4)));
+            if (rd == 0 || hsel < 6) {
+                const half8 x1 = *(const half8*)(u + base + 8 * c8), x2 = *(const half8*)(u + base + 64 + 8 * c8); half8 o1, o2;
+#pragma unroll
+                for (int e = 0; e < 8; ++e) { const float a = (float)x1[e], bq = (float)x2[e]; o1[e] = (h16)(a * cs[e] - bq * sn[e]); o2[e] = (h16)(bq * cs[e] + a * sn[e]); }
+                *(half8*)(u + base + 8 * c8) = o1; *(half8*)(u + base + 64 + 8 * c8) = o2; }
         }
         float y[16]; float ss = 0.f;
 #pragma unroll
@@ -384,24 +397,33 @@
         for (int i = 0; i < 2; ++i)
 #pragma unroll
             for (int j = 0; j < 2; ++j) acc[i][j] = (f32x4){0.f, 0.f, 0.f, 0.f};
-        for (int pos = 0; pos < 32; ++pos) {
-#pragma unroll
-            for (int ks = 0; ks < 4; ++ks) {
-                half8 a[2], bb[2];
-#pragma unroll
-                for (int mt = 0; mt < 2; ++mt) { const int tok = 16 * (n0 + 16 * mt + fr) + pos;
-                    half8 z;
-#pragma unroll
-                    for (int j = 0; j < 8; ++j) z[j] = (h16)0.f;
-                    a[mt] = tok < SEQ ? *(const half8*)(U + (size_t)(b * SEQ + tok) * DINP + coff + 32 * ks + 8 * fq) : z; }
-#pragma unroll
-                for (int nt = 0; nt < 2; ++nt) bb[nt] = *(const half8*)(W1t + (size_t)(32 * w + 16 * nt + fr) * 4096 + pos * 128 + 32 * ks + 8 * fq);
-#pragma unroll
-                for (int mt = 0; mt < 2; ++mt)
-#pragma unroll
-                    for (int nt = 0; nt < 2; ++nt) acc[mt][nt] = __builtin_amdgcn_mfma_f32_16x16x32_f16(a[mt], bb[nt], acc[mt][nt], 0, 0, 0);
-            }
-        }
+        half8 fa[2][4][2], fb[2][4][2];
+        half8 zero8;
+#pragma unroll
+        for (int j = 0; j < 8; ++j) zero8[j] = (h16)0.f;
+        const h16* arow[2]; bool aok0[2];
+#pragma unroll
+        for (int mt = 0; mt < 2; ++mt) arow[mt] = U + (size_t)(b * SEQ + 16 * (n0 + 16 * mt + fr)) * DINP + coff + 8 * fq;
+        const h16* brow[2];
+#pragma unroll
+        for (int nt = 0; nt < 2; ++nt) brow[nt] = W1t + (size_t)(32 * w + 16 * nt + fr) * 4096 + 8 * fq;
+        (void)aok0;
+#define CP_LOAD(buf_, pos_) do { _Pragma("unroll") for (int ks = 0; ks < 4; ++ks) { \
+            _Pragma("unroll") for (int mt = 0; mt < 2; ++mt) { const int tok = 16 * (n0 + 16 * mt + fr) + (pos_); \
+                fa[buf_][ks][mt] = tok < SEQ ? *(const half8*)(arow[mt] + (size_t)(pos_) * DINP + 32 * ks) : zero8; } \
+            _Pragma("unroll") for (int nt = 0; nt < 2; ++nt) fb[buf_][ks][nt] = *(const half8*)(brow[nt] + (pos_) * 128 + 32 * ks); } } while (0)
+#define CP_MMA(buf_) do { _Pragma("unroll") for (int ks = 0; ks < 4; ++ks) _Pragma("unroll") for (int mt = 0; mt < 2; ++mt) _Pragma("unroll") for (int nt = 0; nt < 2; ++nt) \
+            acc[mt][nt] = __builtin_amdgcn_mfma_f32_16x16x32_f16(fa[buf_][ks][mt], fb[buf_][ks][nt], acc[mt][nt], 0, 0, 0); } while (0)
+        CP_LOAD(0, 0);
+#pragma unroll 1
+        for (int pos = 0; pos < 32; pos += 2) {
+            CP_LOAD(1, pos + 1);
+            CP_MMA(0);
+            if (pos + 2 < 32) CP_LOAD(0, pos + 2);
+            CP_MMA(1);
+        }
+#undef CP_LOAD
+#undef CP_MMA
 #pragma unroll
         for (int nt = 0; nt < 2; ++nt) { const int col = 32 * w + 16 * nt + fr; float bias = 0.f;
             for (int q = 0; q < 32; ++q) bias += b1p[q * 256 + col];
@@ -542,36 +564,56 @@
 
 typedef short s16x4 __attribute__((ext_vector_type(4)));
 typedef short s16x8 __attribute__((ext_vector_type(8)));
-__device__ __forceinline__ void af_qk(const LAS unsigned char* kbuf, const half8 (&qf)[2][4], f32x4 (&s)[2][4], bool a0, bool a1, int fr, int fq) {
+template <bool a0, bool a1> __device__ __forceinline__ void af_qk(const LAS unsigned char* kbuf, const unsigned (&kl)[4], const half8 (&qf)[2][4], f32x4 (&s)[2][4]) {
+    const LAS unsigned char* ka[4];
+    { int _ln; asm volatile("v_mov_b32 %0, %1" : "=v"(_ln) : "v"(kl[0]));
+      const int fr_ = _ln & 15, e_ = (_ln >> 4) ^ fr_;
+#pragma unroll
+      for (int ks = 0; ks < 4; ++ks) ka[ks] = kbuf + fr_ * 256 + ((e_ ^ (4 * ks)) << 4); }
+    half8 kf[2][4];
+#pragma unroll
+    for (int ks = 0; ks < 4; ++ks) kf[0][ks] = *(const LAS half8*)(ka[ks]);
 #pragma unroll
     for (int kt = 0; kt < 4; ++kt) {
+        if (kt < 3) {
+#pragma unroll
+            for (int ks = 0; ks < 4; ++ks) kf[(kt + 1) & 1][ks] = *(const LAS half8*)(ka[ks] + (kt + 1) * 4096); }
         s[0][kt] = (f32x4){0.f, 0.f, 0.f, 0.f}; s[1][kt] = (f32x4){0.f, 0.f, 0.f, 0.f};
 #pragma unroll
-        for (int ks = 0; ks < 4; ++ks) { const half8 kf = *(const LAS half8*)(kbuf + (16 * kt + fr) * 272 + ks * 64 + fq * 16);
-            if (a0) s[0][kt] = __builtin_amdgcn_mfma_f32_16x16x32_f16(kf, qf[0][ks], s[0][kt], 0, 0, 0);
-            if (a1) s[1][kt] = __builtin_amdgcn_mfma_f32_16x16x32_f16(kf, qf[1][ks], s[1][kt], 0, 0, 0); }
-    }
-}
-__device__ __forceinline__ void af_pv(const LAS unsigned char* vbuf, const half8 (&pf)[2][2], f32x4 (&o)[2][8], bool a0, bool a1, int fr, int fq) {
+        for (int ks = 0; ks < 4; ++ks) {
+            if (a0) s[0][kt] = __builtin_amdgcn_mfma_f32_16x16x32_f16(kf[kt & 1][ks], qf[0][ks], s[0][kt], 0, 0, 0);
+            if (a1) s[1][kt] = __builtin_amdgcn_mfma_f32_16x16x32_f16(kf[kt & 1][ks], qf[1][ks], s[1][kt], 0, 0, 0); }
+        __builtin_amdgcn_sched_barrier(0);
+    }
+}
+template <bool a0, bool a1> __device__ __forceinline__ void af_pv(const LAS unsigned char* vbuf, unsigned vl0, int z, const half8 (&pf)[2][2], f32x4 (&o)[2][8]) {
     typedef short v4i16_t __attribute__((ext_vector_type(4)));
-#pragma unroll
-    for (int kp = 0; kp < 2; ++kp)
-#pragma unroll
-        for (int dt = 0; dt < 8; ++dt) {
-            const LAS unsigned char* ad = vbuf + (32 * kp + 4 * fq + (fr >> 2)) * 288 + (16 * dt + 4 * (fr & 3)) * 2;
-            const s16x4 lo = __builtin_amdgcn_ds_read_tr16_b64_v4i16((LAS v4i16_t*)ad);
-            const s16x4 hi = __builtin_amdgcn_ds_read_tr16_b64_v4i16((LAS v4i16_t*)(ad + 16 * 288));
+    const LAS unsigned char* rb = vbuf + vl0;
+    s16x4 vr[2][4];
+#define AF_VLOAD(buf_, dt_) do { const LAS unsigned char* _ad = rb + (((dt_) ^ z) << 5); \
+        vr[buf_][0] = __builtin_amdgcn_ds_read_tr16_b64_v4i16((LAS v4i16_t*)_ad); vr[buf_][1] = __builtin_amdgcn_ds_read_tr16_b64_v4i16((LAS v4i16_t*)(_ad + 4096)); \
+        vr[buf_][2] = __builtin_amdgcn_ds_read_tr16_b64_v4i16((LAS v4i16_t*)(_ad + 8192)); vr[buf_][3] = __builtin_amdgcn_ds_read_tr16_b64_v4i16((LAS v4i16_t*)(_ad + 12288)); } while (0)
+    AF_VLOAD(0, 0);
+#pragma unroll
+    for (int dt = 0; dt < 8; ++dt) {
+        if (dt < 7) AF_VLOAD((dt + 1) & 1, dt + 1);
+#pragma unroll
+        for (int kp = 0; kp < 2; ++kp) {
+            const s16x4 lo = vr[dt & 1][2 * kp], hi = vr[dt & 1][2 * kp + 1];
             s16x8 v8; v8[0] = lo[0]; v8[1] = lo[1]; v8[2] = lo[2]; v8[3] = lo[3]; v8[4] = hi[0]; v8[5] = hi[1]; v8[6] = hi[2]; v8[7] = hi[3];
             const half8 vf = __builtin_bit_cast(half8, v8);
             if (a0) o[0][dt] = __builtin_amdgcn_mfma_f32_16x16x32_f16(vf, pf[0][kp], o[0][dt], 0, 0, 0);
             if (a1) o[1][dt] = __builtin_amdgcn_mfma_f32_16x16x32_f16(vf, pf[1][kp], o[1][dt], 0, 0, 0);
         }
-}
-__device__ __forceinline__ void af_maskz(f32x4 (&s)[4], int mbase, int mstep, int fq, int hi, int lo, float SC) {
+        __builtin_amdgcn_sched_barrier(0);
+    }
+#undef AF_VLOAD
+}
+__device__ __forceinline__ void af_maskraw(f32x4 (&s)[4], int mbase, int mstep, int fq, int hi, int lo) {
 #pragma unroll
     for (int kt = 0; kt < 4; ++kt)
 #pragma unroll
-        for (int jj = 0; jj < 4; ++jj) { const int met = mbase + mstep * (16 * kt + 4 * fq + jj); s[kt][jj] = (met <= hi && met > lo) ? s[kt][jj] * SC : -1.0e30f; }
+        for (int jj = 0; jj < 4; ++jj) { const int met = mbase + mstep * (16 * kt + 4 * fq + jj); s[kt][jj] = (met <= hi && met > lo) ? s[kt][jj] : -3.0e38f; }
 }
 __device__ __forceinline__ float af_colmax(const f32x4 (&s)[4]) {
     float v = -1.0e30f;
@@ -586,43 +628,73 @@
         for (int jj = 0; jj < 4; ++jj) { h[jj] = (h16)s[2 * kp][jj]; h[4 + jj] = (h16)s[2 * kp + 1][jj]; }
         pf[kp] = h; }
 }
-__device__ __forceinline__ void af_online(f32x4 (&s)[4], float& m, float& l, f32x4 (&o)[8], half8 (&pf)[2]) {
-    const float mn = fmaxf(m, af_colmax(s)); const float al = __builtin_amdgcn_exp2f(m - mn); m = mn; float ps = 0.f;
+__device__ __forceinline__ float af_rawmax(const f32x4 (&s)[4]) {
+    float v = fmaxf(fmaxf(s[0][0], s[0][1]), fmaxf(s[0][2], s[0][3]));
+#pragma unroll
+    for (int kt = 1; kt < 4; ++kt) v = fmaxf(v, fmaxf(fmaxf(s[kt][0], s[kt][1]), fmaxf(s[kt][2], s[kt][3])));
+    v = fmaxf(v, __shfl_xor(v, 16)); v = fmaxf(v, __shfl_xor(v, 32)); return v;
+}
+__device__ __forceinline__ void af_online_fast(f32x4 (&s)[4], bool colsel, float& m, float& l, f32x4 (&o)[8], half8 (&pf)[2], float SC) {
+    const float mloc = colsel ? af_rawmax(s) * SC : -1.0e30f;
+    const float mn = fmaxf(m, mloc); const float al = __builtin_amdgcn_exp2f(m - mn); m = mn;
+    const float bias = colsel ? -mn : -1.0e30f; float ps = 0.f;
 #pragma unroll
     for (int kt = 0; kt < 4; ++kt)
 #pragma unroll
-        for (int jj = 0; jj < 4; ++jj) { const float p = s[kt][jj] > -1.0e29f ? __builtin_amdgcn_exp2f(s[kt][jj] - mn) : 0.f; s[kt][jj] = p; ps += p; }
+        for (int jj = 0; jj < 4; ++jj) { const float p = __builtin_amdgcn_exp2f(__builtin_fmaf(s[kt][jj], SC, bias)); s[kt][jj] = p; ps += p; }
     l = l * al + ps;
-#pragma unroll
-    for (int dt = 0; dt < 8; ++dt) o[dt] *= al;
+    if (__ballot(al != 1.f) != 0ull) {
+#pragma unroll
+        for (int dt = 0; dt < 8; ++dt) o[dt] *= al; }
     af_pack(s, pf);
 }
-__device__ __forceinline__ void af_write(float* Y, size_t row, int colbase, const f32x4 (&o)[8], float sc, bool accumulate) {
-#pragma unroll
-    for (int dt = 0; dt < 8; ++dt) { float* p = Y + row * 1024 + colbase + 16 * dt; f32x4 v = o[dt] * sc; if (accumulate) v += *(const f32x4*)p; *(f32x4*)p = v; }
+__device__ __forceinline__ float af_write(float* Y, size_t row, int colbase, const f32x4 (&o)[8], float sc, bool accumulate) {
+    float ss = 0.f;
+#pragma unroll
+    for (int dt = 0; dt < 8; ++dt) { float* p = Y + row * 1024 + colbase + 16 * dt; f32x4 v = o[dt] * sc; if (accumulate) v += *(const f32x4*)p; *(f32x4*)p = v;
+        ss += (v[0] * v[0] + v[1] * v[1]) + (v[2] * v[2] + v[3] * v[3]); }
+    return ss;
 }
 __device__ __forceinline__ float af_sigmoid(float x) { return 1.f / (1.f + __expf(-x)); }
 
-#define AF_LOAD(kb_, vb_, gs_, r0_, needv_) do { _Pragma("unroll") for (int _c = 0; _c < 2; ++_c) { const int _id = tid + 512 * _c, _row = _id >> 4, _ch = _id & 15; \
-      const size_t _o = (size_t)((r0_) + _row) * (gs_) + _ch * 8; tk[_c] = *(const u32x4*)((kb_) + _o); if (needv_) tv[_c] = *(const u32x4*)((vb_) + _o); } } while (0)
-#define AF_STORE(buf_, needv_) do { _Pragma("unroll") for (int _c = 0; _c < 2; ++_c) { const int _id = tid + 512 * _c, _row = _id >> 4, _ch = _id & 15; \
-      *(LAS u32x4*)(KT + (buf_) * 17408 + _row * 272 + _ch * 16) = tk[_c]; if (needv_) *(LAS u32x4*)(VT + (buf_) * 18432 + _row * 288 + _ch * 16) = tv[_c]; } } while (0)
+template <bool A0, bool A1>
+__device__ __forceinline__ void af_tile_online(const LAS unsigned char* stage, const unsigned (&kl)[4], unsigned vl0, int vz, const half8 (&qf)[2][4], f32x4 (&s)[2][4],
+                                               float (&m)[2], float (&l)[2], f32x4 (&o)[2][8], bool needmask, int mbase, int fq, const int (&hi)[2], const int (&lo)[2], float SC) {
+    af_qk<A0, A1>(stage, kl, qf, s);
+    half8 pf[2][2];
+    if (A0) { if (needmask) af_maskraw(s[0], mbase, 1, fq, hi[0], lo[0]); af_online_fast(s[0], hi[0] >= 0, m[0], l[0], o[0], pf[0], SC); } else { pf[0][0] = qf[0][0]; pf[0][1] = qf[0][0]; }
+    if (A1) { if (needmask) af_maskraw(s[1], mbase, 1, fq, hi[1], lo[1]); af_online_fast(s[1], hi[1] >= 0, m[1], l[1], o[1], pf[1], SC); } else { pf[1][0] = qf[1][0]; pf[1][1] = qf[1][0]; }
+    af_pv<A0, A1>(stage + 16384, vl0, vz, pf, o);
+}
+#define AF_ISSUE(st_, kb_, vb_, gs_, r0_, needv_) do { int _ln; asm volatile("v_mov_b32 %0, %1" : "=v"(_ln) : "v"(lane)); \
+      _Pragma("unroll") for (int _c = 0; _c < 2; ++_c) { const int _row = 8 * w + 4 * _c + (_ln >> 4); \
+      const h16* _kp = (kb_) + (size_t)((r0_) + _row) * (gs_) + (((_ln & 15) ^ (_row & 15)) << 3); \
+      __builtin_amdgcn_global_load_lds((const unsigned*)_kp, (LAS unsigned*)(lds + (st_) * 32768 + (2 * w + _c) * 1024), 16, 0, 0); \
+      if (needv_) { const h16* _vp = (vb_) + (size_t)((r0_) + _row) * (gs_) + (((_ln & 15) ^ (2 * (_row & 7))) << 3); \
+      __builtin_amdgcn_global_load_lds((const unsigned*)_vp, (LAS unsigned*)(lds + (st_) * 32768 + 16384 + (2 * w + _c) * 1024), 16, 0, 0); } } } while (0)
+#define AF_WAITV(n) asm volatile("s_waitcnt vmcnt(" #n ")" ::: "memory")
+#define AF_BAR() do { __builtin_amdgcn_s_barrier(); asm volatile("" ::: "memory"); } while (0)
 
 __device__ __forceinline__ void attn_fast(const Ptrs& P, LAS unsigned char* lds, int G, int bid) {
     const int tid = threadIdx.x, lane = tid & 63, w = __builtin_amdgcn_readfirstlane(tid >> 6), fr = lane & 15, fq = lane >> 4, qi = fr >> 2, hh = fr & 3;
-    LAS unsigned char* KT = lds;
-    LAS unsigned char* VT = lds + 34816;
-    LAS float* IMP = (LAS float*)(lds + 34816 + 36864) + w * (8 * 132);
-    LAS unsigned* SELM = (LAS unsigned*)(lds + 34816 + 36864 + 33792);
+    LAS float* IMP = (LAS float*)(lds + 98304) + w * (8 * 132);
+    LAS unsigned* SELM = (LAS unsigned*)(lds + 132096);
     const h16* U = (const h16*)(P.ws + WS_U); float* Y = (float*)(P.ws + WS_YACC);
     const float SC = 0.08838834764831845f * 1.4426950408889634f;
     const int NEGBIG = -(1 << 30);
-    for (int pr = bid; pr < 256; pr += G) {
-#pragma unroll 1
-      for (int hf = 0; hf < 2; ++hf) {
-        const int b = pr >> 6, qb = hf ? 127 - (pr & 63) : (pr & 63);
+    unsigned kl[4]; kl[0] = (unsigned)lane; kl[1] = kl[2] = kl[3] = 0u;
+    const int vz = (4 * fq + (fr >> 2)) & 7;
+    const unsigned vl0 = (unsigned)((4 * fq + (fr >> 2)) * 256 + 8 * (fr & 1) + 16 * ((fr >> 1) & 1));
+    const int nunits = (512 + G - 1) / G;
+#pragma unroll 1
+    for (int ui = 0; ui < nunits; ++ui) {
+        int b, qb;
+        if (G == 256) { const int idx = (bid & 1) * 32 + (bid >> 3); b = (bid & 7) >> 1; qb = ui == 0 ? 127 - idx : idx; }
+        else { const int u = ui * G + bid; if (u >= 512) break;
+               b = u >> 7; qb = (((u & 1) ^ ((u >> 8) & 1)) != 0) ? 127 - ((u >> 1) & 63) : ((u >> 1) & 63); }
 #pragma unroll 1
         for (int g = 0; g < 2; ++g) {
+            const int bg = 2 * b + g;
             int tq[2]; tq[0] = 64 * qb + 8 * w + qi; tq[1] = tq[0] + 4;
             const h16* Ub = U + (size_t)b * SEQ * DINP;
             half8 qf[2][4];
@@ -631,29 +703,29 @@
 #pragma unroll
                 for (int ks = 0; ks < 4; ++ks) qf[ct][ks] = *(const half8*)(Ub + (size_t)tq[ct] * DINP + OFF_Q + (4 * g + hh) * 128 + 32 * ks + 8 * fq);
             for (int i = lane; i < 8 * 132; i += 64) IMP[i] = 0.f;
-            u32x4 tk[2], tv[2];
             f32x4 s[2][4];
-            const int colbase = (4 * g + hh) * 128 + 4 * fq;
-            const h16* KC = (const h16*)(P.ws + WS_KCMP) + (size_t)(b * 2 + g) * 512 * 128;
-            const h16* VC = (const h16*)(P.ws + WS_VCMP) + (size_t)(b * 2 + g) * 512 * 128;
+            const h16* KC = (const h16*)(P.ws + WS_KCMP) + (size_t)bg * 512 * 128;
+            const h16* VC = (const h16*)(P.ws + WS_VCMP) + (size_t)bg * 512 * 128;
             const int ntc = ((4 * qb + 2) >> 6) + 1;
             float m[2], l[2];
             m[0] = m[1] = -1.0e30f; l[0] = l[1] = 0.f;
-            AF_LOAD(KC, VC, 128, 0, false); AF_STORE(0, false); __syncthreads();
+            AF_ISSUE(0, KC, VC, 128, 0, false);
+            if (ntc > 1) AF_ISSUE(1, KC, VC, 128, 64, false);
 #pragma unroll 1
             for (int T = 0; T < ntc; ++T) {
-                if (T + 1 < ntc) AF_LOAD(KC, VC, 128, 64 * (T + 1), false);
-                af_qk(KT + (T & 1) * 17408, qf, s, true, true, fr, fq);
-#pragma unroll
-                for (int ct = 0; ct < 2; ++ct) { af_maskz(s[ct], 1024 * T + 31, 16, fq, tq[ct], NEGBIG, SC);
-                    const float mn = fmaxf(m[ct], af_colmax(s[ct])); const float al = __builtin_amdgcn_exp2f(m[ct] - mn); m[ct] = mn; float ps = 0.f;
+                if (T + 1 < ntc) AF_WAITV(2); else AF_WAITV(0);
+                AF_BAR();
+                if (T + 2 < ntc) AF_ISSUE((T + 2) % 3, KC, VC, 128, 64 * (T + 2), false);
+                af_qk<true, true>(lds + (T % 3) * 32768, kl, qf, s);
+#pragma unroll
+                for (int ct = 0; ct < 2; ++ct) {
+                    if (1024 * T + 1039 > 64 * qb) af_maskraw(s[ct], 1024 * T + 31, 16, fq, tq[ct], NEGBIG);
+                    const float mn = fmaxf(m[ct], af_rawmax(s[ct]) * SC); const float al = __builtin_amdgcn_exp2f(m[ct] - mn); m[ct] = mn; float ps = 0.f;
 #pragma unroll
                     for (int kt = 0; kt < 4; ++kt)
 #pragma unroll
-                        for (int jj = 0; jj < 4; ++jj) ps += s[ct][kt][jj] > -1.0e29f ? __builtin_amdgcn_exp2f(s[ct][kt][jj] - mn) : 0.f;
+                        for (int jj = 0; jj < 4; ++jj) ps += __builtin_amdgcn_exp2f(__builtin_fmaf(s[ct][kt][jj], SC, -mn));
                     l[ct] = l[ct] * al + ps; }
-                if (T + 1 < ntc) AF_STORE((T + 1) & 1, false);
-                __syncthreads();
             }
             float il[2];
 #pragma unroll
@@ -663,18 +735,23 @@
             for (int ct = 0; ct < 2; ++ct)
 #pragma unroll
                 for (int dt = 0; dt < 8; ++dt) o[ct][dt] = (f32x4){0.f, 0.f, 0.f, 0.f};
-            AF_LOAD(KC, VC, 128, 0, true); AF_STORE(0, true); __syncthreads();
+            AF_BAR();
+            AF_ISSUE(0, KC, VC, 128, 0, true);
+            if (ntc > 1) AF_ISSUE(1, KC, VC, 128, 64, true);
 #pragma unroll 1
             for (int T = 0; T < ntc; ++T) {
-                if (T + 1 < ntc) AF_LOAD(KC, VC, 128, 64 * (T + 1), true);
-                af_qk(KT + (T & 1) * 17408, qf, s, true, true, fr, fq);
+                if (T + 1 < ntc) AF_WAITV(4); else AF_WAITV(0);
+                AF_BAR();
+                if (T + 2 < ntc) AF_ISSUE((T + 2) % 3, KC, VC, 128, 64 * (T + 2), true);
+                af_qk<true, true>(lds + (T % 3) * 32768, kl, qf, s);
                 half8 pf[2][2];
 #pragma unroll
-                for (int ct = 0; ct < 2; ++ct) { af_maskz(s[ct], 1024 * T + 31, 16, fq, tq[ct], NEGBIG, SC);
+                for (int ct = 0; ct < 2; ++ct) {
+                    if (1024 * T + 1039 > 64 * qb) af_maskraw(s[ct], 1024 * T + 31, 16, fq, tq[ct], NEGBIG);
 #pragma unroll
                     for (int kt = 0; kt < 4; ++kt) {
 #pragma unroll
-                        for (int jj = 0; jj < 4; ++jj) s[ct][kt][jj] = s[ct][kt][jj] > -1.0e29f ? __builtin_amdgcn_exp2f(s[ct][kt][jj] - m[ct]) * il[ct] : 0.f;
+                        for (int jj = 0; jj < 4; ++jj) s[ct][kt][jj] = __builtin_amdgcn_exp2f(__builtin_fmaf(s[ct][kt][jj], SC, -m[ct])) * il[ct];
                         float s4 = (s[ct][kt][0] + s[ct][kt][1]) + (s[ct][kt][2] + s[ct][kt][3]), s3 = s[ct][kt][3];
                         s4 += __shfl_xor(s4, 1); s4 += __shfl_xor(s4, 2); s3 += __shfl_xor(s3, 1); s3 += __shfl_xor(s3, 2);
                         if (hh == 0) { LAS float* ip = IMP + (4 * ct + qi) * 132 + 16 * T + 4 * kt + fq;
@@ -682,14 +759,14 @@
                             __hip_atomic_fetch_add(ip + 1, s3, __ATOMIC_RELAXED, __HIP_MEMORY_SCOPE_WORKGROUP); }
                     }
                     af_pack(s[ct], pf[ct]); }
-                af_pv(VT + (T & 1) * 18432, pf, o, true, true, fr, fq);
-                if (T + 1 < ntc) AF_STORE((T + 1) & 1, true);
-                __syncthreads();
+                af_pv<true, true>(lds + (T % 3) * 32768 + 16384, vl0, vz, pf, o);
             }
 #pragma unroll
-            for (int ct = 0; ct < 2; ++ct) { const size_t row = (size_t)b * SEQ + tq[ct];
-                const float g0 = af_sigmoid((float)U[row * DINP + OFF_GL + (4 * g + hh) * 3 + 0]);
-                af_write(Y, row, colbase, o[ct], g0, false); }
+            for (int ct = 0; ct < 2; ++ct) { int _ln; asm volatile("v_mov_b32 %0, %1" : "=v"(_ln) : "v"(lane));
+                const int fr_ = _ln & 15, fq_ = _ln >> 4, hh_ = fr_ & 3;
+                const size_t row = (size_t)b * SEQ + 64 * qb + 8 * w + 4 * ct + (fr_ >> 2);
+                const float g0 = af_sigmoid((float)U[row * DINP + OFF_GL + (4 * g + hh_) * 3 + 0]);
+                af_write(Y, row, (4 * g + hh_) * 128 + 4 * fq_, o[ct], g0, false); }
             __syncthreads();
 #pragma unroll 1
             for (int ql = 0; ql < 8; ++ql) {
@@ -698,8 +775,10 @@
                 { const int j = lane; const bool valid = j <= qb, forced = (j == 0) || (j == qb) || (j == qb - 1); const float v = rowp[j]; sc0 = valid ? v + (forced ? 1.0e4f : 0.f) : -1.f; rowp[j] = sc0; }
                 { const int j = lane + 64; const bool valid = j <= qb, forced = (j == 0) || (j == qb) || (j == qb - 1); const float v = rowp[j]; sc1 = valid ? v + (forced ? 1.0e4f : 0.f) : -1.f; rowp[j] = sc1; }
                 int r0 = 0, r1 = 0;
-                for (int j = 0; j <= qb; ++j) { const float v = rowp[j];
-                    r0 += (v > sc0 || (v == sc0 && j < lane)) ? 1 : 0; r1 += (v > sc1 || (v == sc1 && j < lane + 64)) ? 1 : 0; }
+                for (int j4 = 0; j4 <= qb; j4 += 4) { const f32x4 v4 = *(const LAS f32x4*)(rowp + j4);
+#pragma unroll
+                    for (int e = 0; e < 4; ++e) { const int j = j4 + e; const float v = v4[e];
+                        r0 += (v > sc0 || (v == sc0 && j < lane)) ? 1 : 0; r1 += (v > sc1 || (v == sc1 && j < lane + 64)) ? 1 : 0; } }
                 const unsigned long long blo = __ballot(r0 < 16 && lane <= qb), bhi = __ballot(r1 < 16 && lane + 64 <= qb);
                 if (lane == 0) { LAS unsigned* sp = SELM + (8 * w + ql) * 4; sp[0] = (unsigned)blo; sp[1] = (unsigned)(blo >> 32); sp[2] = (unsigned)bhi; sp[3] = (unsigned)(bhi >> 32); }
             }
@@ -709,44 +788,68 @@
                 const h16* KB = Ub + (br == 1 ? OFF_KS : OFF_KW) + g * 128;
                 const h16* VB = Ub + (br == 1 ? OFF_VS : OFF_VW) + g * 128;
                 const int j_lo = br == 1 ? 0 : (qb >= 8 ? qb - 8 : 0);
+                const int nt = qb - j_lo + 1;
                 m[0] = m[1] = -1.0e30f; l[0] = l[1] = 0.f;
 #pragma unroll
                 for (int ct = 0; ct < 2; ++ct)
 #pragma unroll
                     for (int dt = 0; dt < 8; ++dt) o[ct][dt] = (f32x4){0.f, 0.f, 0.f, 0.f};
-                AF_LOAD(KB, VB, DINP, 64 * j_lo, true); AF_STORE(0, true); __syncthreads();
-#pragma unroll 1
-                for (int j = j_lo; j <= qb; ++j) {
-                    const int bufi = (j - j_lo) & 1;
-                    if (j + 1 <= qb) AF_LOAD(KB, VB, DINP, 64 * (j + 1), true);
+                AF_ISSUE(0, KB, VB, DINP, 64 * j_lo, true);
+                if (nt > 1) AF_ISSUE(1, KB, VB, DINP, 64 * (j_lo + 1), true);
+                if (nt > 2) AF_ISSUE(2, KB, VB, DINP, 64 * (j_lo + 2), true);
+#pragma unroll 1
+                for (int i = 0; i < nt; ++i) {
+                    const int j = j_lo + i;
+                    if (i + 2 < nt) AF_WAITV(8); else if (i + 1 < nt) AF_WAITV(4); else AF_WAITV(0);
+                    AF_BAR();
+                    if (i + 3 < nt) AF_ISSUE((i + 3) & 3, KB, VB, DINP, 64 * (j + 3), true);
                     int hi[2], lo[2]; bool act[2];
+                    const bool needmask = (j == qb) || (br == 2 && 64 * j <= 64 * qb + 63 - 512);
 #pragma unroll
                     for (int ct = 0; ct < 2; ++ct) {
                         if (br == 1) { const unsigned wd = SELM[(8 * w + 4 * ct + qi) * 4 + (j >> 5)]; const bool bit = (wd >> (j & 31)) & 1u;
                             act[ct] = __ballot(bit) != 0ull; hi[ct] = bit ? tq[ct] : -1; lo[ct] = NEGBIG; }
                         else { act[ct] = true; hi[ct] = tq[ct]; lo[ct] = tq[ct] - 512; }
                     }
-                    if (act[0] || act[1]) {
-                        af_qk(KT + bufi * 17408, qf, s, act[0], act[1], fr, fq);
-                        half8 pf[2][2];
-#pragma unroll
-                        for (int ct = 0; ct < 2; ++ct) {
-                            if (act[ct]) { af_maskz(s[ct], 64 * j, 1, fq, hi[ct], lo[ct], SC); af_online(s[ct], m[ct], l[ct], o[ct], pf[ct]); }
-                            else { pf[ct][0] = qf[ct][0]; pf[ct][1] = qf[ct][0]; }
-                        }
-                        af_pv(VT + bufi * 18432, pf, o, act[0], act[1], fr, fq);
-                    }
-                    if (j + 1 <= qb) AF_STORE(bufi ^ 1, true);
-                    __syncthreads();
+                    const LAS unsigned char* stg = lds + (i & 3) * 32768;
+                    if (act[0] && act[1]) af_tile_online<true, true>(stg, kl, vl0, vz, qf, s, m, l, o, needmask, 64 * j, fq, hi, lo, SC);
+                    else if (act[0])      af_tile_online<true, false>(stg, kl, vl0, vz, qf, s, m, l, o, needmask, 64 * j, fq, hi, lo, SC);
+                    else if (act[1])      af_tile_online<false, true>(stg, kl, vl0, vz, qf, s, m, l, o, needmask, 64 * j, fq, hi, lo, SC);
                 }
 #pragma unroll
-                for (int ct = 0; ct < 2; ++ct) { const size_t row = (size_t)b * SEQ + tq[ct];
+                for (int ct = 0; ct < 2; ++ct) { int _ln; asm volatile("v_mov_b32 %0, %1" : "=v"(_ln) : "v"(lane));
+                    const int fr_ = _ln & 15, fq_ = _ln >> 4, hh_ = fr_ & 3;
+                    const size_t row = (size_t)b * SEQ + 64 * qb + 8 * w + 4 * ct + (fr_ >> 2);
                     float lt = l[ct]; lt += __shfl_xor(lt, 16); lt += __shfl_xor(lt, 32);
-                    const float gg = af_sigmoid((float)U[row * DINP + OFF_GL + (4 * g + hh) * 3 + br]);
-                    af_write(Y, row, colbase, o[ct], lt > 0.f ? gg / lt : 0.f, true); }
+                    const float gg = af_sigmoid((float)U[row * DINP + OFF_GL + (4 * g + hh_) * 3 + br]);
+                    (void)af_write(Y, row, (4 * g + hh_) * 128 + 4 * fq_, o[ct], lt > 0.f ? gg / lt : 0.f, true); }
+                AF_BAR();
             }
         }
-      }
+        {
+            h16* MIX = (h16*)(P.ws + WS_H); const float* gw = P.in[15];
+            int _ln; asm volatile("v_mov_b32 %0, %1" : "=v"(_ln) : "v"(lane));
+            const int fr_ = _ln & 15, fq_ = _ln >> 4, hh_ = fr_ & 3;
+#pragma unroll 1
+            for (int ct = 0; ct < 2; ++ct) {
+                const size_t row = (size_t)b * SEQ + 64 * qb + 8 * w + 4 * ct + (fr_ >> 2);
+                float sv = 0.f;
+#pragma unroll 1
+                for (int g2 = 0; g2 < 2; ++g2)
+#pragma unroll
+                    for (int dt = 0; dt < 8; ++dt) { const f32x4 v = *(const f32x4*)(Y + row * 1024 + (4 * g2 + hh_) * 128 + 16 * dt + 4 * fq_);
+                        sv += (v[0] * v[0] + v[1] * v[1]) + (v[2] * v[2] + v[3] * v[3]); }
+                sv += __shfl_xor(sv, 1); sv += __shfl_xor(sv, 2); sv += __shfl_xor(sv, 16); sv += __shfl_xor(sv, 32);
+                const float rstd = rsqrtf(sv * (1.f / 1024.f) + EPS);
+#pragma unroll 1
+                for (int g2 = 0; g2 < 2; ++g2)
+#pragma unroll
+                    for (int dt = 0; dt < 8; ++dt) { const int ch = (4 * g2 + hh_) * 128 + 16 * dt + 4 * fq_;
+                        const f32x4 v = *(const f32x4*)(Y + row * 1024 + ch); const f32x4 gv = *(const f32x4*)(gw + ch); const f32x4 ov = v * rstd * gv;
+                        u32x2 wv; wv.x = pg8::pk_h2(ov[0], ov[1]); wv.y = pg8::pk_h2(ov[2], ov[3]);
+                        *(u32x2*)(MIX + row * DM + 1024 + ch) = wv; }
+            }
+        }
     }
 }
 
@@ -763,6 +866,68 @@
             u32x2 w; w.x = pg8::pk_h2(o[0], o[1]); w.y = pg8::pk_h2(o[2], o[3]);
             *(u32x2*)(MIX + (size_t)r * DM + 1024 + c) = w; }
     }
+}
+
+
+#define XB_TMO      128
+#define XB_XCNT(j)  (256  + 64 * (j))
+#define XB_XSUB(j)  (1280 + 64 * (j))
+#define XB_XGEN(j)  (2304 + 64 * (j))
+#define XB_TOP      3328
+#define XB_TOPGEN   3392
+#define XCD_BAR_WORDS 3456
+#define XB_SPIN_CAP (1u << 18)
+__device__ __forceinline__ unsigned xb_ld(unsigned* p)              { return __hip_atomic_load(p, __ATOMIC_RELAXED, __HIP_MEMORY_SCOPE_AGENT); }
+__device__ __forceinline__ unsigned xb_add(unsigned* p, unsigned v) { return __hip_atomic_fetch_add(p, v, __ATOMIC_RELAXED, __HIP_MEMORY_SCOPE_AGENT); }
+__device__ __forceinline__ unsigned xb_xcc_id() { return (unsigned)__builtin_amdgcn_s_getreg((3 << 11) | 20) & 0xFu; }
+#define XB_SPIN(cond, bar) do { unsigned _sp = 0; while (cond) { __builtin_amdgcn_s_sleep(1); \
+    if ((++_sp & 255u) == 0u) { if (xb_ld(&(bar)[XB_TMO])) break; if (_sp > XB_SPIN_CAP) { atomicAdd(&(bar)[XB_TMO], 1u); break; } } } } while (0)
+struct XcdBarrier { unsigned* bar; unsigned x; volatile LAS unsigned* st; };
+__device__ __forceinline__ XcdBarrier xcd_barrier_post(unsigned* bar, volatile LAS unsigned* st) {
+    XcdBarrier b; b.bar = bar; b.x = xb_xcc_id(); b.st = st;
+    if (threadIdx.x == 0) (void)xb_add(&bar[XB_XCNT(b.x)], 1u);
+    return b;
+}
+__device__ __forceinline__ void xcd_barrier_complete(unsigned* bar, unsigned x, unsigned& nloc, unsigned& nx) {
+    const unsigned G = gridDim.x * gridDim.y * gridDim.z;
+    unsigned sum, cnt, mine, sp = 0u;
+    for (;;) {
+        sum = 0u; cnt = 0u; mine = 0u;
+#pragma unroll
+        for (unsigned j = 0; j < 16; ++j) { const unsigned c = xb_ld(&bar[XB_XCNT(j)]); sum += c; cnt += (c > 0u) ? 1u : 0u; mine = (j == x) ? c : mine; }
+        if (sum == G) break;
+        __builtin_amdgcn_s_sleep(1);
+        if ((++sp & 255u) == 0u) { if (xb_ld(&bar[XB_TMO])) break; if (sp > XB_SPIN_CAP) { atomicAdd(&bar[XB_TMO], 1u); break; } }
+    }
+    nloc = mine > 0u ? mine : 1u; nx = cnt > 0u ? cnt : 1u;
+}
+__device__ __forceinline__ void xcd_barrier(const XcdBarrier& b) {
+    asm volatile("s_waitcnt vmcnt(0)" ::: "memory");
+    __syncthreads();
+    if (threadIdx.x == 0) {
+        unsigned* bar = b.bar;
+        __builtin_amdgcn_s_waitcnt(0);
+        unsigned nloc = b.st[0], nx = b.st[1];
+        if (nloc == 0u) { xcd_barrier_complete(bar, b.x, nloc, nx); b.st[0] = nloc; b.st[1] = nx; }
+        const unsigned old = xb_add(&bar[XB_XSUB(b.x)], 1u);
+        const unsigned gen = old / nloc;
+        if (old + 1u == (gen + 1u) * nloc) {
+            __builtin_amdgcn_fence(__ATOMIC_RELEASE, "agent");
+            asm volatile("s_waitcnt vmcnt(0)" ::: "memory");
+            const unsigned og = xb_add(&bar[XB_TOP], 1u);
+            const unsigned tg = og / nx;
+            if (og + 1u == (tg + 1u) * nx) xb_add(&bar[XB_TOPGEN], 1u);
+            else XB_SPIN(xb_ld(&bar[XB_TOPGEN]) == tg, bar);
+            __builtin_amdgcn_fence(__ATOMIC_ACQUIRE, "agent");
+            xb_add(&bar[XB_XGEN(b.x)], 1u);
+            asm volatile("s_waitcnt vmcnt(0)" ::: "memory");
+        } else {
+            XB_SPIN(xb_ld(&bar[XB_XGEN(b.x)]) == gen, bar);
+            __builtin_amdgcn_fence(__ATOMIC_ACQUIRE, "agent");
+            asm volatile("s_waitcnt vmcnt(0)" ::: "memory");
+        }
+    }
+    __syncthreads();
 }
 
 constexpr int NPHASE = 12;
@@ -776,8 +941,13 @@
     unsigned char* ws = P.ws;
     const float* mod = (const float*)(ws + WS_MOD);
     const int lo = args.ph_lo, hi = args.ph_hi;
+    volatile LAS unsigned* MISC = (volatile LAS unsigned*)(lds + LDS_BYTES - 64);
+    if (threadIdx.x < 16) MISC[threadIdx.x] = 0u;
+    __syncthreads();
+    XcdBarrier xbar; xbar.bar = (unsigned*)(ws + WS_BAR); xbar.x = 0; xbar.st = MISC;
+    if (hi - lo > 1) xbar = xcd_barrier_post((unsigned*)(ws + WS_BAR), MISC);
 #define PHASE_BEGIN(n) if (lo <= (n) && (n) < hi) {
-#define PHASE_END(n) if ((n) + 1 < hi) { cg::this_grid().sync(); } }
+#define PHASE_END(n) if ((n) + 1 < hi) { if (G != 256) cg::this_grid().sync(); else xcd_barrier(xbar); } }
     PHASE_BEGIN(0) p0_prologue(P, lds, G, bid); PHASE_END(0)
     PHASE_BEGIN(1) norm_mod_rows(P.in[0], P.in[4], mod, 0, 2048, (h16*)(ws + WS_H), G, bid); PHASE_END(1)
     PHASE_BEGIN(2) { pg8::Gemm g{(const h16*)(ws + WS_H), (const h16*)(ws + WS_WIN), NT, DINP, DM}; pg8::StaticOrder S; S.init(NT, DINP, G, bid);
@@ -789,7 +959,6 @@
 #else
     PHASE_BEGIN(5) PHASE_END(5)
 #endif
-    PHASE_BEGIN(6) attn_norm_rows(P, G, bid); PHASE_END(6)
     PHASE_BEGIN(7) { pg8::Gemm g{(const h16*)(ws + WS_H), (const h16*)(ws + WS_WOUT), NT, DM, DM}; pg8::StaticOrder S; S.init(NT, DM, G, bid);
                   pg8::EpiRes E{P.in[0], P.out, mod + 2 * 2048, 12288}; pg8::gemm_phase(lds, g, S, E); } PHASE_END(7)
     PHASE_BEGIN(8) norm_mod_rows(P.out, P.in[17], mod, 3 * 2048, 4 * 2048, (h16*)(ws + WS_H), G, bid); PHASE_END(8)
@@ -818,6 +987,7 @@
         fprintf(stderr, "kernel_launch: cus %d per_cu %d grid %d\n", cus, per_cu, grid);
     }
     if (grid < 0) return;
+    if (hipMemsetAsync((char*)d_ws + WS_BAR, 0, WS_BAR_BYTES, stream) != hipSuccess) { fprintf(stderr, "kernel_launch: memset failed\n"); return; }
     Args a{};
     for (int i = 0; i < 21; ++i) a.p.in[i] = (const float*)d_in[i];
     a.p.out = (float*)d_out; a.p.ws = (unsigned char*)d_ws;
```
